# Optimization experiments

Measured on AMD Instinct MI355X. Metric: run time of the kernel, lower is better.

## Reference

```python
"""Hybrid decoder layer (Hymba-style parallel head groups) with DeepNorm post-normalisation.

Per layer i (post-norm, alpha = (2*DEPTH)**0.25):
  h <- LN_a(alpha*h + 0.5*SwiGLU_1(h))                 macaron half-step FFN
  u  = h @ W_in                                         single combined projection, columns split by head group
  att = MoBA block-sparse causal attention (16 heads) with shared T5 relative-position bias
  rw  = RWKV-7 time mixing (16 heads, 64x64 matrix state per head)
  h <- LN_b(alpha*h + concat(att, rw) @ W_out)
  h <- LN_c(alpha*h + 0.5*SwiGLU_2(h))                 macaron half-step FFN
  h <- LN_d(alpha*h + sigmoid(h @ W_g + b_g) * (p[i] @ W_p))   per-layer input embedding

Inputs: x (BATCH, SEQ, D_MODEL), p (DEPTH, BATCH, SEQ, 256), per-layer parameters stacked on a
leading DEPTH axis, one relative-bias table (32, 16) shared by all layers.
Output: (BATCH, SEQ, D_MODEL).
"""
import math
import jax
import jax.numpy as jnp
from jax import lax

D_MODEL = 2048
BATCH = 2
SEQ = 4096
DEPTH = 1

HEAD_DIM = 64
ATT_HEADS = 16
RWKV_HEADS = 16
ATT_WIDTH = ATT_HEADS * HEAD_DIM
RWKV_WIDTH = RWKV_HEADS * HEAD_DIM
MIX_WIDTH = ATT_WIDTH + RWKV_WIDTH
MOBA_BLOCK = 256
MOBA_TOPK = 3
Q_CHUNK = 128
REL_BUCKETS = 32
REL_MAX_DIST = 128
DECAY_LORA = 64
AAA_LORA = 64
GATE_LORA = 160
RWKV_COLS = 3 * RWKV_WIDTH + DECAY_LORA + AAA_LORA + GATE_LORA
IN_COLS = 3 * ATT_WIDTH + RWKV_COLS
D_FF = 5632
PLE_DIM = 256
LN_EPS = 1e-5
GN_EPS = 64e-5
NEG = -1e30
DEEPNORM_ALPHA = (2 * DEPTH) ** 0.25
DEEPNORM_BETA = (8 * DEPTH) ** -0.25


def layer_norm(x, g, b):
    xf = x.astype(jnp.float32)
    mu = xf.mean(-1, keepdims=True)
    var = jnp.square(xf - mu).mean(-1, keepdims=True)
    return (xf - mu) * lax.rsqrt(var + LN_EPS) * g + b


def swiglu(x, w_gate, w_up, w_down):
    return (jax.nn.silu(x @ w_gate) * (x @ w_up)) @ w_down


def rel_bucket(dist):
    max_exact = REL_BUCKETS // 2
    n = jnp.maximum(dist, 0)
    nf = jnp.maximum(n, 1).astype(jnp.float32)
    large = max_exact + (jnp.log(nf / max_exact) / math.log(REL_MAX_DIST / max_exact)
                         * (REL_BUCKETS - max_exact)).astype(jnp.int32)
    large = jnp.minimum(large, REL_BUCKETS - 1)
    return jnp.where(n < max_exact, n, large)


def moba_attention(q, k, v, rel_bias):
    B, H, S, Dh = q.shape
    nb = -(-S // MOBA_BLOCK)
    pad = nb * MOBA_BLOCK - S
    kp = jnp.pad(k, ((0, 0), (0, 0), (0, pad), (0, 0)))
    vp = jnp.pad(v, ((0, 0), (0, 0), (0, pad), (0, 0)))
    k_blk = kp.reshape(B, H, nb, MOBA_BLOCK, Dh)
    v_blk = vp.reshape(B, H, nb, MOBA_BLOCK, Dh)
    k_mean = k_blk.mean(axis=3)
    topk = min(MOBA_TOPK, nb)
    bias_hb = rel_bias.T.astype(jnp.float32)
    head_idx = jnp.arange(H)[None, :, None, None, None]
    offs = jnp.arange(MOBA_BLOCK)
    scale = Dh ** -0.5
    gather = jax.vmap(jax.vmap(lambda blocks, idx: blocks[idx]))

    def chunk(c):
        q0 = c * Q_CHUNK
        qc = lax.dynamic_slice_in_dim(q, q0, Q_CHUNK, axis=2)
        q_pos = q0 + jnp.arange(Q_CHUNK)
        own = q0 // MOBA_BLOCK
        gate = jnp.einsum('bhqd,bhnd->bhqn', qc, k_mean)
        gate = jnp.where(jnp.arange(nb) < own, gate, -jnp.inf)
        _, sel = lax.top_k(gate, topk)
        sel_ok = jnp.arange(topk) < own
        ks = gather(k_blk, sel)
        vs = gather(v_blk, sel)
        s_sel = jnp.einsum('bhqd,bhqnld->bhqnl', qc, ks) * scale
        k_pos_sel = sel[..., None] * MOBA_BLOCK + offs
        b_sel = bias_hb[head_idx, rel_bucket(q_pos[None, None, :, None, None] - k_pos_sel)]
        s_sel = jnp.where(sel_ok[:, None], s_sel + b_sel, NEG)
        k_own = lax.dynamic_slice_in_dim(kp, own * MOBA_BLOCK, MOBA_BLOCK, axis=2)
        v_own = lax.dynamic_slice_in_dim(vp, own * MOBA_BLOCK, MOBA_BLOCK, axis=2)
        dist_own = q_pos[:, None] - (own * MOBA_BLOCK + offs)[None, :]
        s_own = jnp.einsum('bhqd,bhld->bhql', qc, k_own) * scale
        s_own = jnp.where(dist_own >= 0, s_own + bias_hb[:, rel_bucket(dist_own)], NEG)
        n_sel = topk * MOBA_BLOCK
        logits = jnp.concatenate([s_sel.reshape(B, H, Q_CHUNK, n_sel), s_own], axis=-1)
        probs = jax.nn.softmax(logits, axis=-1)
        p_sel = probs[..., :n_sel].reshape(B, H, Q_CHUNK, topk, MOBA_BLOCK)
        p_own = probs[..., n_sel:]
        return (jnp.einsum('bhqnl,bhqnld->bhqd', p_sel, vs)
                + jnp.einsum('bhql,bhld->bhqd', p_own, v_own))

    outs = lax.map(chunk, jnp.arange(S // Q_CHUNK))
    return outs.transpose(1, 2, 0, 3, 4).reshape(B, H, S, Dh)


def rwkv7_time_mix(u, shift_mix, w0, w2, a0, a2, g2, k_k, k_a, r_k, gn_g, gn_b):
    u = u.astype(jnp.float32)
    B, S, _ = u.shape
    H, N, C = RWKV_HEADS, HEAD_DIM, RWKV_WIDTH
    prev = jnp.pad(u, ((0, 0), (1, 0), (0, 0)))[:, :-1]
    u = u + (prev - u) * shift_mix
    r = u[..., 0:C]
    k = u[..., C:2 * C]
    v = u[..., 2 * C:3 * C]
    wd = u[..., 3 * C:3 * C + DECAY_LORA]
    ad = u[..., 3 * C + DECAY_LORA:3 * C + DECAY_LORA + AAA_LORA]
    gd = u[..., 3 * C + DECAY_LORA + AAA_LORA:]
    w_log = -jax.nn.softplus(-(w0 + jnp.tanh(wd) @ w2)) - 0.5
    decay = jnp.exp(-jnp.exp(w_log))
    a = jax.nn.sigmoid(a0 + ad @ a2)
    g = jax.nn.sigmoid(gd) @ g2
    kk = (k * k_k).reshape(B, S, H, N)
    kk = kk / jnp.maximum(jnp.linalg.norm(kk, axis=-1, keepdims=True), 1e-12)
    k = k * (1.0 + (a - 1.0) * k_a)
    hd = lambda t: t.reshape(B, S, H, N)
    r_h, k_h, v_h, w_h, a_h = hd(r), hd(k), hd(v), hd(decay), hd(a)

    def step(state, inp):
        r_t, w_t, k_t, v_t, aa_t, bb_t = inp
        sa = jnp.einsum('bhij,bhj->bhi', state, aa_t)
        state = (state * w_t[:, :, None, :] + sa[..., None] * bb_t[:, :, None, :]
                 + v_t[..., None] * k_t[:, :, None, :])
        return state, jnp.einsum('bhij,bhj->bhi', state, r_t)

    xs = tuple(t.transpose(1, 0, 2, 3) for t in (r_h, w_h, k_h, v_h, -kk, kk * a_h))
    _, ys = lax.scan(step, jnp.zeros((B, H, N, N), jnp.float32), xs)
    y = ys.transpose(1, 0, 2, 3)
    mu = y.mean(-1, keepdims=True)
    var = jnp.square(y - mu).mean(-1, keepdims=True)
    y = ((y - mu) * lax.rsqrt(var + GN_EPS)).reshape(B, S, C) * gn_g + gn_b
    bonus = (r_h * k_h * r_k).sum(-1, keepdims=True) * v_h
    return (y + bonus.reshape(B, S, C)) * g


def setup_inputs(seed: int = 0) -> dict:
    key = jax.random.key(seed)
    ks = iter(jax.random.split(key, 40))
    nrm = lambda shape, s: jax.random.normal(next(ks), shape, jnp.float32) * s
    gain = lambda shape: 1.0 + nrm(shape, 0.02)
    L = DEPTH
    col_scale = jnp.concatenate([
        jnp.ones((2 * ATT_WIDTH,), jnp.float32),
        jnp.full((ATT_WIDTH,), DEEPNORM_BETA, jnp.float32),
        jnp.ones((2 * RWKV_WIDTH,), jnp.float32),
        jnp.full((RWKV_WIDTH,), DEEPNORM_BETA, jnp.float32),
        jnp.ones((DECAY_LORA + AAA_LORA + GATE_LORA,), jnp.float32)])
    return {
        "x": nrm((BATCH, SEQ, D_MODEL), 1.0),
        "p": nrm((DEPTH, BATCH, SEQ, PLE_DIM), 1.0),
        "ffn1_w_gate": nrm((L, D_MODEL, D_FF), D_MODEL ** -0.5),
        "ffn1_w_up": nrm((L, D_MODEL, D_FF), D_MODEL ** -0.5),
        "ffn1_w_down": nrm((L, D_FF, D_MODEL), DEEPNORM_BETA * D_FF ** -0.5),
        "ln1_g": gain((L, D_MODEL)),
        "ln1_b": nrm((L, D_MODEL), 0.02),
        "w_in": nrm((L, D_MODEL, IN_COLS), D_MODEL ** -0.5) * col_scale,
        "rel_bias": nrm((REL_BUCKETS, ATT_HEADS), 0.5),
        "shift_mix": jax.random.uniform(next(ks), (L, RWKV_COLS), jnp.float32),
        "decay_w0": jax.random.uniform(next(ks), (L, RWKV_WIDTH), jnp.float32, -6.0, 1.0),
        "decay_w2": nrm((L, DECAY_LORA, RWKV_WIDTH), 0.5 * DECAY_LORA ** -0.5),
        "a_a0": nrm((L, RWKV_WIDTH), 0.1),
        "a_a2": nrm((L, AAA_LORA, RWKV_WIDTH), 0.5 * AAA_LORA ** -0.5),
        "gate_g2": nrm((L, GATE_LORA, RWKV_WIDTH), GATE_LORA ** -0.5),
        "k_k": 0.85 + nrm((L, RWKV_WIDTH), 0.05),
        "k_a": 1.0 + nrm((L, RWKV_WIDTH), 0.05),
        "r_k": nrm((L, RWKV_HEADS, HEAD_DIM), 0.1),
        "gn_g": gain((L, RWKV_WIDTH)),
        "gn_b": nrm((L, RWKV_WIDTH), 0.02),
        "w_out": nrm((L, MIX_WIDTH, D_MODEL), DEEPNORM_BETA * MIX_WIDTH ** -0.5),
        "ln2_g": gain((L, D_MODEL)),
        "ln2_b": nrm((L, D_MODEL), 0.02),
        "ffn2_w_gate": nrm((L, D_MODEL, D_FF), D_MODEL ** -0.5),
        "ffn2_w_up": nrm((L, D_MODEL, D_FF), D_MODEL ** -0.5),
        "ffn2_w_down": nrm((L, D_FF, D_MODEL), DEEPNORM_BETA * D_FF ** -0.5),
        "ln3_g": gain((L, D_MODEL)),
        "ln3_b": nrm((L, D_MODEL), 0.02),
        "ple_w_up": nrm((L, PLE_DIM, D_MODEL), DEEPNORM_BETA * PLE_DIM ** -0.5),
        "ple_w_gate": nrm((L, D_MODEL, D_MODEL), D_MODEL ** -0.5),
        "ple_b_gate": nrm((L, D_MODEL), 0.02),
        "ln4_g": gain((L, D_MODEL)),
        "ln4_b": nrm((L, D_MODEL), 0.02),
    }


def reference(x, p, ffn1_w_gate, ffn1_w_up, ffn1_w_down, ln1_g, ln1_b, w_in, rel_bias,
              shift_mix, decay_w0, decay_w2, a_a0, a_a2, gate_g2, k_k, k_a, r_k, gn_g, gn_b,
              w_out, ln2_g, ln2_b, ffn2_w_gate, ffn2_w_up, ffn2_w_down, ln3_g, ln3_b,
              ple_w_up, ple_w_gate, ple_b_gate, ln4_g, ln4_b):
    B, S, _ = x.shape
    h = x.astype(jnp.float32)
    alpha = DEEPNORM_ALPHA
    for i in range(DEPTH):
        h = layer_norm(alpha * h + 0.5 * swiglu(h, ffn1_w_gate[i], ffn1_w_up[i], ffn1_w_down[i]),
                       ln1_g[i], ln1_b[i])
        u = (h @ w_in[i]).astype(jnp.float32)
        heads = lambda t: t.reshape(B, S, ATT_HEADS, HEAD_DIM).transpose(0, 2, 1, 3)
        q = heads(u[..., 0:ATT_WIDTH])
        k = heads(u[..., ATT_WIDTH:2 * ATT_WIDTH])
        v = heads(u[..., 2 * ATT_WIDTH:3 * ATT_WIDTH])
        att = moba_attention(q, k, v, rel_bias)
        att = att.transpose(0, 2, 1, 3).reshape(B, S, ATT_WIDTH)
        rw = rwkv7_time_mix(u[..., 3 * ATT_WIDTH:], shift_mix[i], decay_w0[i], decay_w2[i],
                            a_a0[i], a_a2[i], gate_g2[i], k_k[i], k_a[i], r_k[i], gn_g[i], gn_b[i])
        mix = jnp.concatenate([att, rw], axis=-1) @ w_out[i]
        h = layer_norm(alpha * h + mix, ln2_g[i], ln2_b[i])
        h = layer_norm(alpha * h + 0.5 * swiglu(h, ffn2_w_gate[i], ffn2_w_up[i], ffn2_w_down[i]),
                       ln3_g[i], ln3_b[i])
        e = p[i].astype(jnp.float32) @ ple_w_up[i]
        gate = jax.nn.sigmoid(h @ ple_w_gate[i] + ple_b_gate[i])
        h = layer_norm(alpha * h + gate * e, ln4_g[i], ln4_b[i])
    return h.astype(x.dtype)
```

## Files before the change

kernel.hip:

```cpp
#include <hip/hip_runtime.h>
#include <cstdio>
#include <cstdint>
namespace pg8 {
#define PG8_LAS __attribute__((address_space(3)))
typedef unsigned short bf16_t;
typedef short bf16x8 __attribute__((ext_vector_type(8)));
typedef float f32x4 __attribute__((ext_vector_type(4)));
typedef unsigned u32x4 __attribute__((ext_vector_type(4)));
constexpr int BM = 256, BK = 64, HALF = 128, HTB = HALF * BK * 2  , STAGE_BYTES = 8 * HTB, NXCD = 8, WGM = 8;

__host__ __device__ __forceinline__ int lds_byte(int r, int c) { const int st = (r >> 4) * 2 + (c >> 5), rr = r & 15, cc = c & 31, ob = rr * 64 + cc * 2; return st * 1024 + (ob ^ (((ob >> 9) & 1) << 5)); }
__host__ __device__ __forceinline__ void stage_rc(int b, int& R, int& C) { const int st = b / 1024, sb = b % 1024, swz = sb ^ (((sb >> 9) & 1) << 5); R = (st >> 1) * 16 + swz / 64; C = (st & 1) * 32 + (swz % 64) / 2; }
__host__ __device__ __forceinline__ int perm32(int rho) { const int n = rho >> 4, i = rho & 15; return 8 * (i >> 2) + 4 * n + (i & 3); }

struct Unit { int pm, pn; };
struct Gemm { const bf16_t* A; const bf16_t* Bt; int M, N, K; };

struct StaticOrder {
    int nM, nN, nwg, G, c;
    __host__ __device__ void init(int M, int N, int G_, int c_) { nM = M / BM; nN = N / BM; nwg = nM * nN; G = G_; c = c_; }
    __host__ __device__ bool next(int i, Unit& u) const {
        const long L = (long)i * G + c; if (L >= nwg) return false;
        int wgid = (int)L; { const int q = nwg / NXCD, r = nwg % NXCD, xcd = wgid % NXCD, off = wgid / NXCD; wgid = (xcd < r ? xcd * (q + 1) : r * (q + 1) + (xcd - r) * q) + off; }
        const int nig = WGM * nN, gid = wgid / nig, fm = gid * WGM, gsz = (nM - fm) < WGM ? (nM - fm) : WGM;
        u.pm = fm + ((wgid % nig) % gsz); u.pn = (wgid % nig) / gsz; return true;
    }
    __device__ __forceinline__ void a_ready(const Unit&) const {}
    __device__ __forceinline__ void done(const Unit&) const {}
};

__device__ __forceinline__ unsigned cvt_pk_bf16(float lo, float hi) { unsigned r; asm volatile("v_cvt_pk_bf16_f32 %0, %1, %2" : "=v"(r) : "v"(lo), "v"(hi)); return r; }
typedef float f32x2 __attribute__((ext_vector_type(2)));
__device__ __forceinline__ f32x2 gelu_pk(f32x2 v) {
    const f32x2 av = __builtin_elementwise_abs(v), d = av * 0.2316418882f + 1.0f;
    f32x2 t; t.x = __builtin_amdgcn_rcpf(d.x); t.y = __builtin_amdgcn_rcpf(d.y);
    f32x2 q = t * 0.5307027145f + (-0.7265760135f); q = q * t + 0.7107068705f; q = q * t + (-0.142248368f); q = q * t + 0.127414796f; q = q * t;
    const f32x2 s = (v * v) * (-0.72134752044f);
    f32x2 e; e.x = __builtin_amdgcn_exp2f(s.x); e.y = __builtin_amdgcn_exp2f(s.y);
    const f32x2 m = v * (q * e), r = v - m;
    f32x2 o; o.x = v.x < 0.f ? m.x : r.x; o.y = v.y < 0.f ? m.y : r.y; return o;
}

template <int ACT  > struct EpiBf16 {
    static constexpr bool PERM = true, AFTER_DRAIN = false; static_assert(ACT == 0 || ACT == 1, "EpiBf16: ACT is 0 (none) or 1 (gelu_pk)");
    bf16_t* O; int ldc; const float* bias; int split_cols; size_t split_stride; float scale0;
    __device__ __forceinline__ void operator()(const f32x4 (&acc)[2][2][4][2], const Unit& u, int wr, int wc, int fr, int fq) const {
        const int row0 = u.pm * BM + wr * 64 + fr; int colt = u.pn * BM; bf16_t* base = O;
        float sc = 1.f; if (split_cols) { const int t = colt / split_cols; base += (size_t)t * split_stride; colt -= t * split_cols; if (t == 0) sc = scale0; }
        const int col0 = colt + wc * 32 + 8 * fq, bcol0 = u.pn * BM + wc * 32 + 8 * fq;
        f32x4 bv[2][2];
#pragma unroll
        for (int bj = 0; bj < 2; ++bj)
#pragma unroll
            for (int n = 0; n < 2; ++n) bv[bj][n] = bias ? *(const f32x4*)(bias + bcol0 + bj * HALF + 4 * n) : (f32x4){0.f, 0.f, 0.f, 0.f};
#pragma unroll
        for (int ai = 0; ai < 2; ++ai)
#pragma unroll
            for (int m = 0; m < 4; ++m) { bf16_t* rowp = base + (size_t)(row0 + ai * HALF + m * 16) * ldc + col0;
#pragma unroll
                for (int bj = 0; bj < 2; ++bj) { f32x4 v0 = acc[ai][bj][m][0] + bv[bj][0], v1 = acc[ai][bj][m][1] + bv[bj][1];
                    if (ACT == 1) { f32x2 a = gelu_pk((f32x2){v0[0], v0[1]}), b = gelu_pk((f32x2){v0[2], v0[3]}), c = gelu_pk((f32x2){v1[0], v1[1]}), d = gelu_pk((f32x2){v1[2], v1[3]});
                        v0 = (f32x4){a.x, a.y, b.x, b.y}; v1 = (f32x4){c.x, c.y, d.x, d.y}; }
                    v0 = v0 * sc; v1 = v1 * sc; u32x4 w; w.x = cvt_pk_bf16(v0[0], v0[1]); w.y = cvt_pk_bf16(v0[2], v0[3]); w.z = cvt_pk_bf16(v1[0], v1[1]); w.w = cvt_pk_bf16(v1[2], v1[3]);
                    *(u32x4*)(rowp + bj * HALF) = w; } }
    }
};
__device__ __forceinline__ float sigmoid_f(float x) { return __builtin_amdgcn_rcpf(1.0f + __builtin_amdgcn_exp2f(-1.4426950408889634f * x)); }
struct EpiSwiGLU {
    static constexpr bool PERM = true, AFTER_DRAIN = false;
    bf16_t* O; int ldc;
    __device__ __forceinline__ void operator()(const f32x4 (&acc)[2][2][4][2], const Unit& u, int wr, int wc, int fr, int fq) const {
        const int row0 = u.pm * BM + wr * 64 + fr; const int col0 = u.pn * HALF + wc * 32 + 8 * fq;
#pragma unroll
        for (int ai = 0; ai < 2; ++ai)
#pragma unroll
            for (int m = 0; m < 4; ++m) { bf16_t* rowp = O + (size_t)(row0 + ai * HALF + m * 16) * ldc + col0;
                const f32x4 g0 = acc[ai][0][m][0], g1 = acc[ai][0][m][1], u0 = acc[ai][1][m][0], u1 = acc[ai][1][m][1];
                f32x4 h0, h1;
#pragma unroll
                for (int i = 0; i < 4; ++i) { h0[i] = g0[i] * sigmoid_f(g0[i]) * u0[i]; h1[i] = g1[i] * sigmoid_f(g1[i]) * u1[i]; }
                u32x4 w; w.x = cvt_pk_bf16(h0[0], h0[1]); w.y = cvt_pk_bf16(h0[2], h0[3]); w.z = cvt_pk_bf16(h1[0], h1[1]); w.w = cvt_pk_bf16(h1[2], h1[3]);
                *(u32x4*)rowp = w; }
    }
};
struct EpiResid {
    static constexpr bool PERM = false, AFTER_DRAIN = false;
    const float* base; float* out; int ldc; float alpha, s;
    __device__ __forceinline__ void operator()(const f32x4 (&acc)[2][2][4][2], const Unit& u, int wr, int wc, int fr, int fq) const {
        const int col0 = u.pn * BM + wc * 32 + 4 * fq;
#pragma unroll
        for (int ai = 0; ai < 2; ++ai)
#pragma unroll
            for (int m = 0; m < 4; ++m) { const size_t off = (size_t)(u.pm * BM + ai * HALF + wr * 64 + m * 16 + fr) * ldc + col0;
#pragma unroll
                for (int bj = 0; bj < 2; ++bj)
#pragma unroll
                    for (int n = 0; n < 2; ++n) { const f32x4 bs = *(const f32x4*)(base + off + bj * HALF + n * 16);
                        *(f32x4*)(out + off + bj * HALF + n * 16) = bs * alpha + acc[ai][bj][m][n] * s; }
                if (m & 1) asm volatile("" ::: "memory"); }
    }
};
struct EpiPle {
    static constexpr bool PERM = false, AFTER_DRAIN = false;
    const float* base; float* out; const bf16_t* e; const float* bias; int ldc; float alpha;
    __device__ __forceinline__ void operator()(const f32x4 (&acc)[2][2][4][2], const Unit& u, int wr, int wc, int fr, int fq) const {
        typedef unsigned u32x2v __attribute__((ext_vector_type(2)));
        const int col0 = u.pn * BM + wc * 32 + 4 * fq;
        f32x4 bv[2][2];
#pragma unroll
        for (int bj = 0; bj < 2; ++bj)
#pragma unroll
            for (int n = 0; n < 2; ++n) bv[bj][n] = *(const f32x4*)(bias + col0 + bj * HALF + n * 16);
#pragma unroll
        for (int ai = 0; ai < 2; ++ai)
#pragma unroll
            for (int m = 0; m < 4; ++m) { const size_t off = (size_t)(u.pm * BM + ai * HALF + wr * 64 + m * 16 + fr) * ldc + col0;
#pragma unroll
                for (int bj = 0; bj < 2; ++bj)
#pragma unroll
                    for (int n = 0; n < 2; ++n) { const f32x4 bs = *(const f32x4*)(base + off + bj * HALF + n * 16);
                        const u32x2v ew = *(const u32x2v*)(e + off + bj * HALF + n * 16);
                        f32x4 ev; ev[0] = __uint_as_float(ew.x << 16); ev[1] = __uint_as_float(ew.x & 0xffff0000u); ev[2] = __uint_as_float(ew.y << 16); ev[3] = __uint_as_float(ew.y & 0xffff0000u);
                        const f32x4 a = acc[ai][bj][m][n] + bv[bj][n]; f32x4 o;
#pragma unroll
                        for (int i = 0; i < 4; ++i) o[i] = bs[i] * alpha + sigmoid_f(a[i]) * ev[i];
                        *(f32x4*)(out + off + bj * HALF + n * 16) = o; }
                if (m & 1) asm volatile("" ::: "memory"); }
    }
};

struct RowStats { const float* st; float inv_n, eps;
    __device__ __forceinline__ void get(int row, float& mu, float& rstd) const { const float s = st[2 * row], q = st[2 * row + 1]; mu = s * inv_n; const float var = q * inv_n - mu * mu; rstd = __builtin_amdgcn_rsqf(fmaxf(var, 0.f) + eps); } };
template <bool LNB>
struct EpiResidLN {
    static constexpr bool PERM = false, AFTER_DRAIN = false;
    const float* base; float* out; bf16_t* zb; int ldc; float alpha, s; RowStats bst; const float* bg; const float* bb; float* stats_out;
    __device__ __forceinline__ void operator()(const f32x4 (&acc)[2][2][4][2], const Unit& u, int wr, int wc, int fr, int fq) const {
        typedef unsigned u32x2v __attribute__((ext_vector_type(2)));
        const int col0 = u.pn * BM + wc * 32 + 4 * fq;
#pragma unroll
        for (int ai = 0; ai < 2; ++ai)
#pragma unroll
            for (int m = 0; m < 4; ++m) { const int row = u.pm * BM + ai * HALF + wr * 64 + m * 16 + fr; const size_t off = (size_t)row * ldc + col0;
                float mu = 0.f, rstd = 1.f; if (LNB) bst.get(row, mu, rstd);
                float rs = 0.f, rq = 0.f;
#pragma unroll
                for (int bj = 0; bj < 2; ++bj)
#pragma unroll
                    for (int n = 0; n < 2; ++n) { f32x4 bs = *(const f32x4*)(base + off + bj * HALF + n * 16);
                        if (LNB) bs = (bs - mu) * rstd * *(const f32x4*)(bg + col0 + bj * HALF + n * 16) + *(const f32x4*)(bb + col0 + bj * HALF + n * 16);
                        const f32x4 o = bs * alpha + acc[ai][bj][m][n] * s;
                        *(f32x4*)(out + off + bj * HALF + n * 16) = o;
                        u32x2v w; w.x = cvt_pk_bf16(o[0], o[1]); w.y = cvt_pk_bf16(o[2], o[3]); *(u32x2v*)(zb + off + bj * HALF + n * 16) = w;
                        rs += (o[0] + o[1]) + (o[2] + o[3]); rq += (o[0] * o[0] + o[1] * o[1]) + (o[2] * o[2] + o[3] * o[3]); }
                rs += __shfl_xor(rs, 16); rq += __shfl_xor(rq, 16); rs += __shfl_xor(rs, 32); rq += __shfl_xor(rq, 32);
                if (fq == 0) { atomicAdd(stats_out + 2 * row, rs); atomicAdd(stats_out + 2 * row + 1, rq); }
                asm volatile("" ::: "memory"); }
    }
};
struct EpiBf16LN {
    static constexpr bool PERM = true, AFTER_DRAIN = false;
    bf16_t* O; int ldc; RowStats st; const float* c1; const float* c2;
    __device__ __forceinline__ void operator()(const f32x4 (&acc)[2][2][4][2], const Unit& u, int wr, int wc, int fr, int fq) const {
        const int row0 = u.pm * BM + wr * 64 + fr; const int col0 = u.pn * BM + wc * 32 + 8 * fq;
#pragma unroll
        for (int ai = 0; ai < 2; ++ai)
#pragma unroll
            for (int m = 0; m < 4; ++m) { const int row = row0 + ai * HALF + m * 16; bf16_t* rowp = O + (size_t)row * ldc + col0;
                float mu, rstd; st.get(row, mu, rstd); const float rm = rstd * mu;
#pragma unroll
                for (int bj = 0; bj < 2; ++bj) { const float* c1p = c1 + col0 + bj * HALF; const float* c2p = c2 + col0 + bj * HALF;
                    const f32x4 v0 = acc[ai][bj][m][0] * rstd - *(const f32x4*)(c1p) * rm + *(const f32x4*)(c2p), v1 = acc[ai][bj][m][1] * rstd - *(const f32x4*)(c1p + 4) * rm + *(const f32x4*)(c2p + 4);
                    u32x4 w; w.x = cvt_pk_bf16(v0[0], v0[1]); w.y = cvt_pk_bf16(v0[2], v0[3]); w.z = cvt_pk_bf16(v1[0], v1[1]); w.w = cvt_pk_bf16(v1[2], v1[3]);
                    *(u32x4*)(rowp + bj * HALF) = w; }
                asm volatile("" ::: "memory"); }
    }
};
struct EpiSwiGLULN {
    static constexpr bool PERM = true, AFTER_DRAIN = false;
    bf16_t* O; int ldc; RowStats st; const float* c1; const float* c2;
    __device__ __forceinline__ void operator()(const f32x4 (&acc)[2][2][4][2], const Unit& u, int wr, int wc, int fr, int fq) const {
        const int row0 = u.pm * BM + wr * 64 + fr; const int col0 = u.pn * HALF + wc * 32 + 8 * fq; const int ci = u.pn * BM + wc * 32 + 8 * fq;
#pragma unroll
        for (int ai = 0; ai < 2; ++ai)
#pragma unroll
            for (int m = 0; m < 4; ++m) { const int row = row0 + ai * HALF + m * 16; bf16_t* rowp = O + (size_t)row * ldc + col0;
                float mu, rstd; st.get(row, mu, rstd); const float rm = rstd * mu;
                const f32x4 g0 = acc[ai][0][m][0] * rstd - *(const f32x4*)(c1 + ci) * rm + *(const f32x4*)(c2 + ci), g1 = acc[ai][0][m][1] * rstd - *(const f32x4*)(c1 + ci + 4) * rm + *(const f32x4*)(c2 + ci + 4);
                const f32x4 u0 = acc[ai][1][m][0] * rstd - *(const f32x4*)(c1 + ci + HALF) * rm + *(const f32x4*)(c2 + ci + HALF), u1 = acc[ai][1][m][1] * rstd - *(const f32x4*)(c1 + ci + HALF + 4) * rm + *(const f32x4*)(c2 + ci + HALF + 4);
                f32x4 h0, h1;
#pragma unroll
                for (int i = 0; i < 4; ++i) { h0[i] = g0[i] * sigmoid_f(g0[i]) * u0[i]; h1[i] = g1[i] * sigmoid_f(g1[i]) * u1[i]; }
                u32x4 w; w.x = cvt_pk_bf16(h0[0], h0[1]); w.y = cvt_pk_bf16(h0[2], h0[3]); w.z = cvt_pk_bf16(h1[0], h1[1]); w.w = cvt_pk_bf16(h1[2], h1[3]);
                *(u32x4*)rowp = w; asm volatile("" ::: "memory"); }
    }
};
struct EpiPleLN {
    static constexpr bool PERM = false, AFTER_DRAIN = false;
    const float* base; float* out; const bf16_t* e; const float* bias; int ldc; float alpha; RowStats st; const float* bg; const float* bb; const float* c1; const float* c2;
    __device__ __forceinline__ void operator()(const f32x4 (&acc)[2][2][4][2], const Unit& u, int wr, int wc, int fr, int fq) const {
        typedef unsigned u32x2v __attribute__((ext_vector_type(2)));
        const int col0 = u.pn * BM + wc * 32 + 4 * fq;
#pragma unroll
        for (int bj = 0; bj < 2; ++bj)
#pragma unroll
            for (int n = 0; n < 2; ++n) { const int cc = col0 + bj * HALF + n * 16;
                const f32x4 bv = *(const f32x4*)(bias + cc), gv = *(const f32x4*)(bg + cc), bbv = *(const f32x4*)(bb + cc), c1v = *(const f32x4*)(c1 + cc), c2v = *(const f32x4*)(c2 + cc);
#pragma unroll
                for (int ai = 0; ai < 2; ++ai)
#pragma unroll
                    for (int m = 0; m < 4; ++m) { const int row = u.pm * BM + ai * HALF + wr * 64 + m * 16 + fr; const size_t off = (size_t)row * ldc + cc;
                        float mu, rstd; st.get(row, mu, rstd); const float rm = rstd * mu;
                        const f32x4 bs = (*(const f32x4*)(base + off) - mu) * rstd * gv + bbv;
                        const u32x2v ew = *(const u32x2v*)(e + off);
                        f32x4 ev; ev[0] = __uint_as_float(ew.x << 16); ev[1] = __uint_as_float(ew.x & 0xffff0000u); ev[2] = __uint_as_float(ew.y << 16); ev[3] = __uint_as_float(ew.y & 0xffff0000u);
                        const f32x4 a = acc[ai][bj][m][n] * rstd - c1v * rm + c2v + bv; f32x4 o;
#pragma unroll
                        for (int i = 0; i < 4; ++i) o[i] = bs[i] * alpha + sigmoid_f(a[i]) * ev[i];
                        *(f32x4*)(out + off) = o; }
                asm volatile("" ::: "memory"); }
    }
};

struct EpiResidLNip {
    static constexpr bool PERM = false, AFTER_DRAIN = false;
    float* io; bf16_t* zb; float* st; const float* gb; int ldc, nrows; float alpha, s, inv_n, eps;
    __device__ __forceinline__ void operator()(const f32x4 (&acc)[2][2][4][2], const Unit& u, int wr, int wc, int fr, int fq) const {
        typedef unsigned u32x2v __attribute__((ext_vector_type(2)));
        const int col0 = u.pn * BM + wc * 32 + 4 * fq;
#pragma unroll
        for (int ai = 0; ai < 2; ++ai)
#pragma unroll
            for (int m = 0; m < 4; ++m) { const int row = u.pm * BM + ai * HALF + wr * 64 + m * 16 + fr; const size_t off = (size_t)row * ldc + col0;
                const float sm = st[2 * row], sq = st[2 * row + 1]; const float mu = sm * inv_n; const float rstd = __builtin_amdgcn_rsqf(fmaxf(sq * inv_n - mu * mu, 0.f) + eps);
                float rs = 0.f, rq = 0.f;
#pragma unroll
                for (int bj = 0; bj < 2; ++bj)
#pragma unroll
                    for (int n = 0; n < 2; ++n) { const int cc = col0 + bj * HALF + n * 16; f32x4 bs = *(const f32x4*)(io + off + bj * HALF + n * 16);
                        bs = (bs - mu) * rstd * *(const f32x4*)(gb + cc) + *(const f32x4*)(gb + ldc + cc);
                        const f32x4 o = bs * alpha + acc[ai][bj][m][n] * s;
                        *(f32x4*)(io + off + bj * HALF + n * 16) = o;
                        u32x2v w; w.x = cvt_pk_bf16(o[0], o[1]); w.y = cvt_pk_bf16(o[2], o[3]); *(u32x2v*)(zb + off + bj * HALF + n * 16) = w;
                        rs += (o[0] + o[1]) + (o[2] + o[3]); rq += (o[0] * o[0] + o[1] * o[1]) + (o[2] * o[2] + o[3] * o[3]); }
                rs += __shfl_xor(rs, 16); rq += __shfl_xor(rq, 16); rs += __shfl_xor(rs, 32); rq += __shfl_xor(rq, 32);
                if (fq == 0) { atomicAdd(st + 2 * nrows + 2 * row, rs); atomicAdd(st + 2 * nrows + 2 * row + 1, rq); }
                asm volatile("" ::: "memory"); }
    }
};
template <class Epi, class Sched, bool ALIGN_EPI = false, bool SP2 = false>
__device__ __forceinline__ void gemm_phase(PG8_LAS unsigned char* lds, const Gemm g, const Sched& S, const Epi& E) {
    const int tid = threadIdx.x, wid = __builtin_amdgcn_readfirstlane(tid >> 6), lane = tid & 63, wr = wid >> 2, wc = wid & 3, fr = lane & 15, fq = lane >> 4;
    const int K = g.K, nt = K / BK;
    unsigned voffA[2], voffB[2];
#pragma unroll
    for (int i = 0; i < 2; ++i) { int R, C; stage_rc(tid * 16 + i * 8192, R, C); const int Rb = Epi::PERM ? ((R & ~31) + perm32(R & 31)) : R;
        voffA[i] = (unsigned)(R * K + C) * 2u; voffB[i] = (unsigned)(Rb * K + C) * 2u; }
    const size_t kstep = (size_t)(BK * 2);
    const size_t hstep = (size_t)HALF * K * 2;
    const size_t tstep = 2 * hstep;
    const unsigned ldsw = (unsigned)wid * 1024u;
    const int aoff = lds_byte(wr * 64 + fr, fq * 8), boff = lds_byte(wc * 32 + fr, fq * 8);
#define PG8_SA(b, h) (((b) * 2 + (h)) * HTB)
#define PG8_SB(b, h) ((4 + (b) * 2 + (h)) * HTB)
#define PG8_STAGE(bufoff, gbase, voff) do { _Pragma("unroll") for (int _i = 0; _i < 2; ++_i) \
        __builtin_amdgcn_global_load_lds((const unsigned*)((const char*)(gbase) + (voff)[_i]), (PG8_LAS unsigned*)(lds + (bufoff) + ldsw + _i * 8192), 16, 0, 0); } while (0)
#define PG8_LDA(dst, b, h) do { _Pragma("unroll") for (int m = 0; m < 4; ++m) _Pragma("unroll") for (int k = 0; k < 2; ++k) dst[m][k] = *(const PG8_LAS bf16x8*)(lds + PG8_SA(b, h) + aoff + m * 2048 + k * 1024); } while (0)
#define PG8_LDB(dst, b, h) do { _Pragma("unroll") for (int n = 0; n < 2; ++n) _Pragma("unroll") for (int k = 0; k < 2; ++k) dst[n][k] = *(const PG8_LAS bf16x8*)(lds + PG8_SB(b, h) + boff + n * 2048 + k * 1024); } while (0)
#define PG8_MMA(ai, bj, At, Bt) do { __builtin_amdgcn_s_setprio(1); _Pragma("unroll") for (int m = 0; m < 4; ++m) _Pragma("unroll") for (int n = 0; n < 2; ++n) _Pragma("unroll") for (int k = 0; k < 2; ++k) \
        acc[ai][bj][m][n] = __builtin_amdgcn_mfma_f32_16x16x32_bf16(Bt[n][k], At[m][k], acc[ai][bj][m][n], 0, 0, 0); __builtin_amdgcn_s_setprio(0); } while (0)
#define PG8_WAIT_V(n) asm volatile("s_waitcnt vmcnt(" #n ")" ::: "memory")
#define PG8_WAIT_L(n) asm volatile("s_waitcnt lgkmcnt(" #n ")" ::: "memory")
#define PG8_BAR __builtin_amdgcn_s_barrier()
#define PG8_SCHED __builtin_amdgcn_sched_barrier(0)
    Unit cur, nxt; int ui = 0;
    if (!S.next(0, cur)) return;
    f32x4 acc[2][2][4][2];
#pragma unroll
    for (int a = 0; a < 2; ++a)
#pragma unroll
        for (int b = 0; b < 2; ++b)
#pragma unroll
            for (int m = 0; m < 4; ++m)
#pragma unroll
                for (int n = 0; n < 2; ++n) acc[a][b][m][n] = (f32x4){0.f, 0.f, 0.f, 0.f};
    bf16x8 At[4][2], B0[2][2], B1[2][2];
    const char* cA = (const char*)g.A + (size_t)cur.pm * tstep; const char* cB = (const char*)g.Bt + (size_t)cur.pn * tstep;
    S.a_ready(cur);
    if constexpr (SP2) {
        PG8_STAGE(PG8_SB(0, 0), cB, voffB); PG8_STAGE(PG8_SB(0, 1), cB + hstep, voffB); PG8_STAGE(PG8_SA(0, 0), cA, voffA); PG8_STAGE(PG8_SA(0, 1), cA + hstep, voffA);
        if (wr == 1) PG8_BAR;
        PG8_WAIT_V(2); PG8_BAR;
        PG8_STAGE(PG8_SB(1, 0), cB + kstep, voffB); PG8_STAGE(PG8_SA(1, 0), cA + kstep, voffA); PG8_STAGE(PG8_SB(1, 1), cB + hstep + kstep, voffB);
        PG8_WAIT_V(6); PG8_BAR;
    } else {
        PG8_STAGE(PG8_SB(0, 0), cB, voffB); PG8_STAGE(PG8_SA(0, 0), cA, voffA); PG8_STAGE(PG8_SB(0, 1), cB + hstep, voffB); PG8_STAGE(PG8_SA(0, 1), cA + hstep, voffA);
        if (wr == 1) PG8_BAR;
        PG8_WAIT_V(4); PG8_BAR;
        PG8_STAGE(PG8_SB(1, 0), cB + kstep, voffB); PG8_STAGE(PG8_SA(1, 0), cA + kstep, voffA); PG8_STAGE(PG8_SB(1, 1), cB + hstep + kstep, voffB);
        PG8_WAIT_V(6); PG8_BAR;
    }
    for (;;) {
        const bool has_next = S.next(ui + 1, nxt);
        const char* nA = has_next ? (const char*)g.A + (size_t)nxt.pm * tstep : cA; const char* nB = has_next ? (const char*)g.Bt + (size_t)nxt.pn * tstep : cB;
        for (int t = 0; t < nt; t += 2) {
            const bool last = (t == nt - 2);
            const char* a1 = cA + (size_t)(t + 1) * kstep;
            const char* a2 = last ? nA : cA + (size_t)(t + 2) * kstep; const char* b2 = last ? nB : cB + (size_t)(t + 2) * kstep;
            const char* a3 = a2 + kstep; const char* b3 = b2 + kstep;
            if (last && has_next) S.a_ready(nxt);
            if constexpr (SP2) {
            PG8_LDB(B0, 0, 0); PG8_LDB(B1, 0, 1); PG8_SCHED; PG8_LDA(At, 0, 0); PG8_STAGE(PG8_SA(1, 1), a1 + hstep, voffA);
            PG8_WAIT_V(8); PG8_WAIT_L(0); PG8_BAR; PG8_MMA(0, 0, At, B0); PG8_MMA(0, 1, At, B1); PG8_BAR; PG8_SCHED;
            PG8_LDA(At, 0, 1); PG8_STAGE(PG8_SB(0, 0), b2, voffB); PG8_STAGE(PG8_SB(0, 1), b2 + hstep, voffB); PG8_STAGE(PG8_SA(0, 0), a2, voffA);
            PG8_WAIT_V(8); PG8_WAIT_L(0); PG8_BAR; PG8_MMA(1, 0, At, B0); PG8_MMA(1, 1, At, B1); PG8_BAR; PG8_SCHED;
            PG8_LDB(B0, 1, 0); PG8_LDB(B1, 1, 1); PG8_SCHED; PG8_LDA(At, 1, 0); PG8_STAGE(PG8_SA(0, 1), a2 + hstep, voffA);
            PG8_WAIT_V(8); PG8_WAIT_L(0); PG8_BAR; PG8_MMA(0, 0, At, B0); PG8_MMA(0, 1, At, B1); PG8_BAR; PG8_SCHED;
            PG8_LDA(At, 1, 1); PG8_STAGE(PG8_SB(1, 0), b3, voffB); PG8_STAGE(PG8_SB(1, 1), b3 + hstep, voffB); PG8_STAGE(PG8_SA(1, 0), a3, voffA);
            PG8_WAIT_V(8); PG8_WAIT_L(0); PG8_BAR; PG8_MMA(1, 0, At, B0); PG8_MMA(1, 1, At, B1); PG8_BAR; PG8_SCHED;
            } else {
            PG8_LDB(B0, 0, 0); PG8_SCHED; PG8_LDA(At, 0, 0); PG8_STAGE(PG8_SA(1, 1), a1 + hstep, voffA);
            PG8_WAIT_L(8); PG8_BAR; PG8_WAIT_L(0); PG8_MMA(0, 0, At, B0); PG8_BAR; PG8_SCHED;
            PG8_LDB(B1, 0, 1); PG8_STAGE(PG8_SB(0, 0), b2, voffB);
            PG8_BAR; PG8_WAIT_L(0); PG8_MMA(0, 1, At, B1); PG8_BAR;
            PG8_LDA(At, 0, 1); PG8_STAGE(PG8_SA(0, 0), a2, voffA);
            PG8_BAR; PG8_WAIT_L(0); PG8_MMA(1, 0, At, B0); PG8_BAR; PG8_SCHED;
            PG8_STAGE(PG8_SB(0, 1), b2 + hstep, voffB);
            PG8_WAIT_V(6); PG8_BAR; PG8_MMA(1, 1, At, B1); PG8_BAR;
            PG8_LDB(B0, 1, 0); PG8_SCHED; PG8_LDA(At, 1, 0); PG8_STAGE(PG8_SA(0, 1), a2 + hstep, voffA);
            PG8_WAIT_L(8); PG8_BAR; PG8_WAIT_L(0); PG8_MMA(0, 0, At, B0); PG8_BAR; PG8_SCHED;
            PG8_LDB(B1, 1, 1); PG8_STAGE(PG8_SB(1, 0), b3, voffB);
            PG8_BAR; PG8_WAIT_L(0); PG8_MMA(0, 1, At, B1); PG8_BAR;
            PG8_LDA(At, 1, 1); PG8_STAGE(PG8_SA(1, 0), a3, voffA);
            PG8_BAR; PG8_WAIT_L(0); PG8_MMA(1, 0, At, B0); PG8_BAR; PG8_SCHED;
            PG8_STAGE(PG8_SB(1, 1), b3 + hstep, voffB);
            PG8_WAIT_V(6); PG8_BAR; PG8_MMA(1, 1, At, B1); PG8_BAR;
            }
        }
        if constexpr (ALIGN_EPI) { if (wr == 0) PG8_BAR; }
        if constexpr (!Epi::AFTER_DRAIN) { E(acc, cur, wr, wc, fr, fq); S.done(cur); }
        if (!has_next) break;
#pragma unroll
        for (int a = 0; a < 2; ++a)
#pragma unroll
            for (int b = 0; b < 2; ++b)
#pragma unroll
                for (int m = 0; m < 4; ++m)
#pragma unroll
                    for (int n = 0; n < 2; ++n) acc[a][b][m][n] = (f32x4){0.f, 0.f, 0.f, 0.f};
        cur = nxt; cA = nA; cB = nB; ++ui;
        if constexpr (ALIGN_EPI) { if (wr == 1) PG8_BAR; }
    }
    PG8_WAIT_V(0);
    if constexpr (!ALIGN_EPI) { if (wr == 0) PG8_BAR; }
    PG8_BAR;
    if constexpr (Epi::AFTER_DRAIN) { E.fused(acc, cur, wr, wc, fr, fq, lds, wid, lane); S.done(cur); }
#undef PG8_SA
#undef PG8_SB
#undef PG8_STAGE
#undef PG8_LDA
#undef PG8_LDB
#undef PG8_MMA
#undef PG8_WAIT_V
#undef PG8_WAIT_L
#undef PG8_BAR
#undef PG8_SCHED
}
}

constexpr int NWAVES = 8, NT = NWAVES * 64;
constexpr int BATCH = 2, SEQ = 4096, DM = 2048, M = BATCH * SEQ;
constexpr int DFF = 5632, NGU = 2 * DFF;
constexpr int INC = 6432, INP = 6656;
constexpr int AW = 1024, RW = 1024, NH = 16, HD = 64;
constexpr int PLE = 256;
constexpr int UQ = 0, UK = 1024, UV = 2048, UR = 3072;
constexpr float LN_EPS = 1e-5f, GN_EPS = 64e-5f;
constexpr float ALPHA = 1.189207115002721f;
constexpr float LOG2E = 1.4426950408889634f;

constexpr size_t MiB = 1u << 20;
constexpr size_t WS_CTL = 0, CTL_ZERO_BYTES = 1 * MiB;
constexpr size_t WS_WGU = 2 * MiB;
constexpr size_t WS_WD = 46 * MiB;
constexpr size_t WS_WIN = 68 * MiB;
constexpr size_t WS_WOUT = 94 * MiB;
constexpr size_t WS_WPG = 102 * MiB;
constexpr size_t WS_WPU = 110 * MiB;
constexpr size_t WS_SMALL = 111 * MiB;
constexpr size_t WS_XB = 112 * MiB;
constexpr size_t WS_BIG = 144 * MiB;
constexpr size_t WS_MIX = 248 * MiB;
constexpr size_t WS_SCAN = 280 * MiB;
constexpr size_t WS_F2 = 312 * MiB;
constexpr size_t WS_PB = 392 * MiB;
constexpr size_t WS_END = 396 * MiB;
constexpr size_t SM_W2T = 0, SM_A2T = 131072, SM_G2T = 262144, SM_KMEAN = 655360;
constexpr size_t WS_BONUS = 1 * MiB;
static_assert(SM_G2T + 1024 * 192 * 2 <= SM_KMEAN && SM_KMEAN + 2 * 16 * 16 * 64 * 2 <= MiB, "small map");
constexpr int CW_TMO = 0, CW_BAR = 4096, CW_QUEUE = 8192;
constexpr size_t WS_STATS = 65536, WS_CVEC = 262144, WS_GB = 425984;
static_assert(WS_STATS + 3 * 2 * (size_t)M * 4 <= WS_CVEC && WS_CVEC + 2 * (size_t)(INP + NGU + DM) * 4 <= CTL_ZERO_BYTES, "control region map");

constexpr int RING_BYTES = 131072;
constexpr int LDSCTL_OFF = RING_BYTES, MISC_OFF = LDSCTL_OFF + 320;
constexpr int LDS_BYTES = 147456;

#define GAS __attribute__((address_space(1)))
#define LAS __attribute__((address_space(3)))
typedef unsigned short bf16;
typedef unsigned v4u __attribute__((ext_vector_type(4)));
typedef unsigned v2u __attribute__((ext_vector_type(2)));
typedef float f32x4 __attribute__((ext_vector_type(4)));
typedef float f32x16 __attribute__((ext_vector_type(16)));
typedef short bf16x8 __attribute__((ext_vector_type(8)));
typedef short s16x4 __attribute__((ext_vector_type(4)));
typedef GAS unsigned gu32;
#define RLX_AGENT __ATOMIC_RELAXED, __HIP_MEMORY_SCOPE_AGENT
#define LDS_WAIT() asm volatile("s_waitcnt lgkmcnt(0)" ::: "memory")
#define VM_WAIT() asm volatile("s_waitcnt vmcnt(0)" ::: "memory")
__device__ __forceinline__ unsigned f2bf(float f) { unsigned u = __builtin_bit_cast(unsigned, f); return (u + 0x7fffu + ((u >> 16) & 1u)) >> 16; }
__device__ __forceinline__ unsigned pk2(float lo, float hi) { return f2bf(lo) | (f2bf(hi) << 16); }
__device__ __forceinline__ float bf2f(unsigned short b) { return __uint_as_float((unsigned)b << 16); }
__device__ __forceinline__ float bflo(unsigned w) { return __uint_as_float(w << 16); }
__device__ __forceinline__ float bfhi(unsigned w) { return __uint_as_float(w & 0xffff0000u); }

#define XB_TMO      128
#define XB_XCNT(j)  (256  + 64 * (j))
#define XB_XSUB(j)  (1280 + 64 * (j))
#define XB_XGEN(j)  (2304 + 64 * (j))
#define XB_TOP      3328
#define XB_TOPGEN   3392
#define XCD_BAR_WORDS 3456
#define XB_SPIN_CAP (1u << 18)
__device__ __forceinline__ unsigned xb_ld(unsigned* p)              { return __hip_atomic_load(p, __ATOMIC_RELAXED, __HIP_MEMORY_SCOPE_AGENT); }
__device__ __forceinline__ unsigned xb_add(unsigned* p, unsigned v) { return __hip_atomic_fetch_add(p, v, __ATOMIC_RELAXED, __HIP_MEMORY_SCOPE_AGENT); }
__device__ __forceinline__ unsigned xb_xcc_id() { return (unsigned)__builtin_amdgcn_s_getreg((3 << 11) | 20) & 0xFu; }
#define XB_SPIN(cond, bar) do { unsigned _sp = 0; while (cond) { __builtin_amdgcn_s_sleep(1); \
    if ((++_sp & 255u) == 0u) { if (xb_ld(&(bar)[XB_TMO])) break; if (_sp > XB_SPIN_CAP) { atomicAdd(&(bar)[XB_TMO], 1u); break; } } } } while (0)
struct XcdBarrier { unsigned* bar; unsigned x; volatile LAS unsigned* st; };
__device__ __forceinline__ XcdBarrier xcd_barrier_post(unsigned* bar, volatile LAS unsigned* st) {
    XcdBarrier b; b.bar = bar; b.x = xb_xcc_id(); b.st = st;
    if (threadIdx.x == 0) (void)xb_add(&bar[XB_XCNT(b.x)], 1u);
    return b;
}
__device__ __forceinline__ void xcd_barrier_complete(unsigned* bar, unsigned x, unsigned& nloc, unsigned& nx) {
    const unsigned G = gridDim.x * gridDim.y * gridDim.z;
    unsigned sum, cnt, mine, sp = 0u;
    for (;;) {
        sum = 0u; cnt = 0u; mine = 0u;
#pragma unroll
        for (unsigned j = 0; j < 16; ++j) { const unsigned c = xb_ld(&bar[XB_XCNT(j)]); sum += c; cnt += (c > 0u) ? 1u : 0u; mine = (j == x) ? c : mine; }
        if (sum == G) break;
        __builtin_amdgcn_s_sleep(1);
        if ((++sp & 255u) == 0u) { if (xb_ld(&bar[XB_TMO])) break; if (sp > XB_SPIN_CAP) { atomicAdd(&bar[XB_TMO], 1u); break; } }
    }
    nloc = mine > 0u ? mine : 1u; nx = cnt > 0u ? cnt : 1u;
}
__device__ __forceinline__ void xcd_barrier(const XcdBarrier& b) {
    asm volatile("s_waitcnt vmcnt(0)" ::: "memory");
    __syncthreads();
    if (threadIdx.x == 0) {
        unsigned* bar = b.bar;
        __builtin_amdgcn_s_waitcnt(0);
        unsigned nloc = b.st[0], nx = b.st[1];
        if (nloc == 0u) { xcd_barrier_complete(bar, b.x, nloc, nx); b.st[0] = nloc; b.st[1] = nx; }
        const unsigned old = xb_add(&bar[XB_XSUB(b.x)], 1u);
        const unsigned gen = old / nloc;
        if (old + 1u == (gen + 1u) * nloc) {
            __builtin_amdgcn_fence(__ATOMIC_RELEASE, "agent");
            asm volatile("s_waitcnt vmcnt(0)" ::: "memory");
            const unsigned og = xb_add(&bar[XB_TOP], 1u);
            const unsigned tg = og / nx;
            if (og + 1u == (tg + 1u) * nx) xb_add(&bar[XB_TOPGEN], 1u);
            else XB_SPIN(xb_ld(&bar[XB_TOPGEN]) == tg, bar);
            __builtin_amdgcn_fence(__ATOMIC_ACQUIRE, "agent");
            xb_add(&bar[XB_XGEN(b.x)], 1u);
            asm volatile("s_waitcnt vmcnt(0)" ::: "memory");
        } else {
            XB_SPIN(xb_ld(&bar[XB_XGEN(b.x)]) == gen, bar);
            __builtin_amdgcn_fence(__ATOMIC_ACQUIRE, "agent");
            asm volatile("s_waitcnt vmcnt(0)" ::: "memory");
        }
    }
    __syncthreads();
}

struct Args { const float* in[33]; float* out; unsigned char* ws; int ph_lo, ph_hi; };
struct Frame {
    LAS unsigned char* lds;
    int tid, lane, wave, G, bid;
    const float* const* in;
    float* hz;
    unsigned char* ws;
};
__device__ __forceinline__ float wave_sum(float v) {
#pragma unroll
    for (int o = 1; o < 64; o <<= 1) v += __shfl_xor(v, o);
    return v;
}
__device__ __forceinline__ unsigned cvtpk(float lo, float hi) { typedef float f2 __attribute__((ext_vector_type(2))); typedef __bf16 b2 __attribute__((ext_vector_type(2))); f2 v = {lo, hi}; b2 b = __builtin_convertvector(v, b2); return __builtin_bit_cast(unsigned, b); }
__device__ __forceinline__ float swapmax(float m) { auto rr = __builtin_amdgcn_permlane32_swap(__float_as_uint(m), __float_as_uint(m), false, false); return fmaxf(__uint_as_float(rr[0]), __uint_as_float(rr[1])); }
__device__ __forceinline__ float swapsum(float m) { auto rr = __builtin_amdgcn_permlane32_swap(__float_as_uint(m), __float_as_uint(m), false, false); return __uint_as_float(rr[0]) + __uint_as_float(rr[1]); }

struct TrItem { f32x4 v[8]; };
__device__ __forceinline__ void tr_load(TrItem& T, const float* W, int Kvalid, int N, int k0, int n0, int lane) {
#pragma unroll
    for (int i = 0; i < 8; ++i) { const int kk = (lane >> 3) + 8 * i; T.v[i] = (f32x4){0.f, 0.f, 0.f, 0.f}; if (k0 + kk < Kvalid) T.v[i] = *(const GAS f32x4*)(W + (size_t)(k0 + kk) * N + n0 + 4 * (lane & 7)); }
}
template <bool LNF>
__device__ __forceinline__ void tr_store(const TrItem& T, bf16* WT, int ldo, int orow0, LAS float* scr, int k0, int lane, const float* gk, const float* bk, float* c1, float* c2) {
#pragma unroll
    for (int i = 0; i < 8; ++i) { const int kk = (lane >> 3) + 8 * i; LAS float* d = scr + kk * 33 + 4 * (lane & 7); d[0] = T.v[i][0]; d[1] = T.v[i][1]; d[2] = T.v[i][2]; d[3] = T.v[i][3]; }
    LDS_WAIT(); asm volatile("" ::: "memory");
    const int c = lane & 7;
    float gg[8], bb[8];
    if (LNF) { const f32x4 g0 = *(const GAS f32x4*)(gk + k0 + 8 * c), g1 = *(const GAS f32x4*)(gk + k0 + 8 * c + 4), b0 = *(const GAS f32x4*)(bk + k0 + 8 * c), b1 = *(const GAS f32x4*)(bk + k0 + 8 * c + 4);
#pragma unroll
        for (int i = 0; i < 4; ++i) { gg[i] = g0[i]; gg[4 + i] = g1[i]; bb[i] = b0[i]; bb[4 + i] = b1[i]; } }
#pragma unroll
    for (int j = 0; j < 4; ++j) { const int n = (lane >> 3) + 8 * j; const LAS float* s = scr + (8 * c) * 33 + n;
        float w[8];
#pragma unroll
        for (int i = 0; i < 8; ++i) w[i] = s[i * 33];
        float s1 = 0.f, s2 = 0.f;
        if (LNF) {
#pragma unroll
            for (int i = 0; i < 8; ++i) { s2 += bb[i] * w[i]; w[i] *= gg[i]; } }
        v4u o; o.x = pk2(w[0], w[1]); o.y = pk2(w[2], w[3]); o.z = pk2(w[4], w[5]); o.w = pk2(w[6], w[7]);
        *(GAS v4u*)(WT + (size_t)(orow0 + n) * ldo + k0 + 8 * c) = o;
        if (LNF) { s1 = (bflo(o.x) + bfhi(o.x)) + (bflo(o.y) + bfhi(o.y)) + (bflo(o.z) + bfhi(o.z)) + (bflo(o.w) + bfhi(o.w));
            s1 += __shfl_xor(s1, 1); s2 += __shfl_xor(s2, 1); s1 += __shfl_xor(s1, 2); s2 += __shfl_xor(s2, 2); s1 += __shfl_xor(s1, 4); s2 += __shfl_xor(s2, 4);
            if (c == 0) { atomicAdd(c1 + orow0 + n, s1); atomicAdd(c2 + orow0 + n, s2); } } }
    LDS_WAIT(); asm volatile("" ::: "memory");
}
template <bool LNF = false>
__device__ __forceinline__ void transpose_job(Frame& F, const float* W, int Kvalid, int Kpad, int N, bf16* WT, int ldo, int mode, int& base, const float* gk = nullptr, const float* bk = nullptr, float* c1 = nullptr, float* c2 = nullptr, int wrank = -1, int wcount = 0) {
    LAS float* scr = (LAS float*)(F.lds + F.wave * 16384);
    const int gw = (wrank >= 0) ? wrank : F.bid * NWAVES + F.wave, NGW = (wrank >= 0) ? wcount : F.G * NWAVES;
    const int nblk = N / 32, items = (Kpad / 64) * nblk;
    const int first = (gw - base % NGW + NGW) % NGW;
#define TR_DECODE(it, k0_, n0_, orow_) const int k0_ = 64 * ((it) / nblk), n0_ = 32 * ((it) % nblk), orow_ = (mode == 0) ? n0_ : ((n0_ >> 7) * 256 + (mode == 2 ? 128 : 0) + (n0_ & 127))
    TrItem A, B;
    int it = first;
    if (it < items) { TR_DECODE(it, k0, n0, orow); (void)orow; tr_load(A, W, Kvalid, N, k0, n0, F.lane); }
    while (it < items) {
        { const int nx = it + NGW; if (nx < items) { TR_DECODE(nx, k1, n1, orow1); (void)orow1; tr_load(B, W, Kvalid, N, k1, n1, F.lane); }
          TR_DECODE(it, k0, n0, orow); (void)n0; tr_store<LNF>(A, WT, ldo, orow, scr, k0, F.lane, gk, bk, c1, c2); it = nx; }
        if (it >= items) break;
        { const int nx = it + NGW; if (nx < items) { TR_DECODE(nx, k1, n1, orow1); (void)orow1; tr_load(A, W, Kvalid, N, k1, n1, F.lane); }
          TR_DECODE(it, k0, n0, orow); (void)n0; tr_store<LNF>(B, WT, ldo, orow, scr, k0, F.lane, gk, bk, c1, c2); it = nx; }
    }
#undef TR_DECODE
    base += items;
}
__device__ __forceinline__ void convert_bf16(Frame& F, const float* src, bf16* dst, size_t n) {
    const size_t gt = (size_t)F.bid * NT + F.tid, NGT = (size_t)F.G * NT, n8 = n / 8;
    for (size_t i = gt; i < n8; i += 4 * NGT) { f32x4 a[4], b[4];
#pragma unroll
        for (int u = 0; u < 4; ++u) if (i + u * NGT < n8) { a[u] = *(const GAS f32x4*)(src + (i + u * NGT) * 8); b[u] = *(const GAS f32x4*)(src + (i + u * NGT) * 8 + 4); }
#pragma unroll
        for (int u = 0; u < 4; ++u) if (i + u * NGT < n8) { v4u o; o.x = pk2(a[u][0], a[u][1]); o.y = pk2(a[u][2], a[u][3]); o.z = pk2(b[u][0], b[u][1]); o.w = pk2(b[u][2], b[u][3]); *(GAS v4u*)(dst + (i + u * NGT) * 8) = o; } }
}
template <bool LNF>
__device__ __forceinline__ void ffn_weights(Frame& F, int gi, int ui, int di, bf16* Wgu_dst, bf16* Wd_dst, int& base, const float* gk = nullptr, const float* bk = nullptr, float* c1 = nullptr, float* c2 = nullptr, int wrank = -1, int wcount = 0) {
    transpose_job<LNF>(F, F.in[gi], DM, DM, DFF, Wgu_dst, DM, 1, base, gk, bk, c1, c2, wrank, wcount);
    transpose_job<LNF>(F, F.in[ui], DM, DM, DFF, Wgu_dst, DM, 2, base, gk, bk, c1, c2, wrank, wcount);
    transpose_job<false>(F, F.in[di], DFF, DFF, DM, Wd_dst, DFF, 0, base, nullptr, nullptr, nullptr, nullptr, wrank, wcount);
}

template <bool WRITE_BF16>
__device__ __forceinline__ void ln_phase(Frame& F, float* hz, const float* g, const float* b, bf16* hb) {
    const int gw = F.bid * NWAVES + F.wave, NGW = F.G * NWAVES;
    f32x4 gv[8], bv[8];
#pragma unroll
    for (int j = 0; j < 8; ++j) { gv[j] = *(const GAS f32x4*)(g + F.lane * 4 + 256 * j); bv[j] = *(const GAS f32x4*)(b + F.lane * 4 + 256 * j); }
    for (int m = gw; m < M; m += NGW) {
        GAS f32x4* xr = (GAS f32x4*)(hz + (size_t)m * DM) + F.lane;
        f32x4 v[8]; float s = 0.f;
#pragma unroll
        for (int j = 0; j < 8; ++j) { v[j] = xr[64 * j]; s += (v[j][0] + v[j][1]) + (v[j][2] + v[j][3]); }
        const float mean = wave_sum(s) * (1.f / DM); float s2 = 0.f;
#pragma unroll
        for (int j = 0; j < 8; ++j) { v[j] = v[j] - mean; s2 += (v[j][0] * v[j][0] + v[j][1] * v[j][1]) + (v[j][2] * v[j][2] + v[j][3] * v[j][3]); }
        const float rstd = 1.f / sqrtf(wave_sum(s2) * (1.f / DM) + LN_EPS);
#pragma unroll
        for (int j = 0; j < 8; ++j) { v[j] = v[j] * rstd * gv[j] + bv[j]; xr[64 * j] = v[j]; }
        if (WRITE_BF16) { GAS v2u* o8 = (GAS v2u*)(hb + (size_t)m * DM) + F.lane;
#pragma unroll
            for (int j = 0; j < 8; ++j) { v2u w; w.x = pk2(v[j][0], v[j][1]); w.y = pk2(v[j][2], v[j][3]); o8[64 * j] = w; } }
    }
}

__device__ __forceinline__ int crow(int r, int hi) { return (r & 3) + 8 * (r >> 2) + 4 * hi; }
__device__ __forceinline__ float red32(float v) {
#pragma unroll
    for (int o = 1; o < 32; o <<= 1) v += __shfl_xor(v, o);
    return v;
}
__device__ __forceinline__ void kmean_tasks(Frame& F) {
    const bf16* ub = (const bf16*)(F.ws + WS_BIG); bf16* km = (bf16*)(F.ws + WS_SMALL + SM_KMEAN);
    if (F.wave >= 2) return;
    for (int task = F.bid * 2 + F.wave; task < BATCH * 16 * NH; task += F.G * 2) {
        const int b = task >> 8, blk = (task >> 4) & 15, h = task & 15;
        const int par = F.lane >> 5, dp = F.lane & 31;
        const GAS unsigned* p = (const GAS unsigned*)(ub + (size_t)(b * SEQ + blk * 256 + par) * INP + UK + h * HD) + dp;
        float lo[16], hi_[16];
#pragma unroll
        for (int u = 0; u < 16; ++u) { lo[u] = 0.f; hi_[u] = 0.f; }
#pragma unroll 1
        for (int i = 0; i < 128; i += 16) {
            unsigned wv[16];
#pragma unroll
            for (int u = 0; u < 16; ++u) wv[u] = p[(size_t)(2 * (i + u)) * (INP / 2)];
#pragma unroll
            for (int u = 0; u < 16; ++u) { lo[u] += bflo(wv[u]); hi_[u] += bfhi(wv[u]); }
        }
        float sl = 0.f, sh = 0.f;
#pragma unroll
        for (int u = 0; u < 16; ++u) { sl += lo[u]; sh += hi_[u]; }
        sl += __shfl_xor(sl, 32); sh += __shfl_xor(sh, 32);
        if (par == 0) *(GAS unsigned*)(km + ((b * NH + h) * 16 + blk) * HD + 2 * dp) = pk2(sl * (1.f / 256.f), sh * (1.f / 256.f));
    }
}
__device__ __forceinline__ void shifted4(const bf16* ucol  , bool first_is_seq_start, float mix, float (&o)[4]) {
    float pv = first_is_seq_start ? 0.f : bf2f(*(ucol - INP));
#pragma unroll
    for (int i = 0; i < 4; ++i) { const float c = bf2f(ucol[(size_t)i * INP]); o[i] = c + (pv - c) * mix; pv = c; }
}
constexpr int PA_W = 0, PA_A = 4608, PA_G = 9216, PA_PITCH = 144, PG_PITCH = 400;
__device__ __forceinline__ void prep_tile(Frame& F, int tile) {
    const bf16* ub = (const bf16*)(F.ws + WS_BIG);
    const int m0 = tile * 32;
    const float* shift_mix = F.in[9];
    LAS unsigned char* L = F.lds;
    for (int idx = F.tid; idx < 32 * 288; idx += NT) {
        const int t = idx / 288, k = idx - t * 288, m = m0 + t;
        const bf16* up = ub + (size_t)m * INP + UR + 3072 + k;
        const float cur = bf2f(*up), prev = ((m & (SEQ - 1)) == 0) ? 0.f : bf2f(*(up - INP));
        const float us = cur + (prev - cur) * shift_mix[3072 + k];
        if (k < 64) { const float e2 = __expf(2.f * us); *(LAS bf16*)(L + PA_W + t * PA_PITCH + k * 2) = (bf16)f2bf(1.f - 2.f / (e2 + 1.f)); }
        else if (k < 128) *(LAS bf16*)(L + PA_A + t * PA_PITCH + (k - 64) * 2) = (bf16)f2bf(us);
        else *(LAS bf16*)(L + PA_G + t * PG_PITCH + (k - 128) * 2) = (bf16)f2bf(1.f / (1.f + __expf(-us)));
    }
    for (int idx = F.tid; idx < 32 * 32; idx += NT) *(LAS bf16*)(L + PA_G + (idx >> 5) * PG_PITCH + (160 + (idx & 31)) * 2) = 0;
    __syncthreads();
    const bf16* w2t = (const bf16*)(F.ws + WS_SMALL + SM_W2T); const bf16* a2t = (const bf16*)(F.ws + WS_SMALL + SM_A2T); const bf16* g2t = (const bf16*)(F.ws + WS_SMALL + SM_G2T);
    const float *w0 = F.in[10], *a0 = F.in[12], *k_k = F.in[15], *k_a = F.in[16], *r_k = F.in[17];
    bf16* SR = (bf16*)(F.ws + WS_SCAN); bf16* SE = SR + (size_t)M * RW; bf16* SKP = SE + (size_t)M * RW; bf16* SV = SKP + (size_t)M * RW;
    bf16* SKK = SV + (size_t)M * RW; bf16* SBB = SKK + (size_t)M * RW; bf16* SGG = SBB + (size_t)M * RW;
    float* bonus = (float*)(F.ws + WS_BONUS);
    const int r32 = F.lane & 31, hi = F.lane >> 5;
    const bool seq0 = (m0 & (SEQ - 1)) == 0;
    for (int hp = 0; hp < 2; ++hp) {
        const int head = 2 * F.wave + hp;
        float n2[16], bon[16];
#pragma unroll
        for (int r = 0; r < 16; ++r) { n2[r] = 0.f; bon[r] = 0.f; }
        for (int nt = 0; nt < 2; ++nt) {
            const int c = head * 64 + 32 * nt + r32;
            f32x16 accA = {};
#pragma unroll
            for (int ks = 0; ks < 4; ++ks) { const bf16x8 af = *(const LAS bf16x8*)(L + PA_A + r32 * PA_PITCH + (16 * ks + 8 * hi) * 2); const bf16x8 bfr = *(const GAS bf16x8*)(a2t + c * 64 + 16 * ks + 8 * hi);
                accA = __builtin_amdgcn_mfma_f32_32x32x16_bf16(af, bfr, accA, 0, 0, 0); }
            const float a0c = a0[c], kkc = k_k[c], kac = k_a[c], rkc = r_k[c], mixr = shift_mix[c], mixk = shift_mix[1024 + c];
#pragma unroll
            for (int g = 0; g < 4; ++g) { const int tb = 8 * g + 4 * hi; float rr[4], kr[4];
                shifted4(ub + (size_t)(m0 + tb) * INP + UR + c, seq0 && tb == 0, mixr, rr);
                shifted4(ub + (size_t)(m0 + tb) * INP + UR + 1024 + c, seq0 && tb == 0, mixk, kr);
#pragma unroll
                for (int i = 0; i < 4; ++i) { const int r = 4 * g + i; const float a = 1.f / (1.f + __expf(-(a0c + accA[r])));
                    const float kq = kr[i] * kkc; n2[r] += kq * kq; bon[r] += rr[i] * kr[i] * (1.f + (a - 1.f) * kac) * rkc; } }
        }
        float inv[16];
#pragma unroll
        for (int r = 0; r < 16; ++r) { const float s = red32(n2[r]); inv[r] = 1.f / fmaxf(sqrtf(s), 1e-12f); bon[r] = red32(bon[r]); }
        if (r32 == 0) {
#pragma unroll
            for (int r = 0; r < 16; ++r) bonus[(size_t)(m0 + crow(r, hi)) * NH + head] = bon[r]; }
        for (int nt = 0; nt < 2; ++nt) {
            const int c = head * 64 + 32 * nt + r32;
            f32x16 accA = {}, accW = {}, accG = {};
#pragma unroll
            for (int ks = 0; ks < 4; ++ks) { const bf16x8 af = *(const LAS bf16x8*)(L + PA_A + r32 * PA_PITCH + (16 * ks + 8 * hi) * 2); const bf16x8 bfr = *(const GAS bf16x8*)(a2t + c * 64 + 16 * ks + 8 * hi);
                accA = __builtin_amdgcn_mfma_f32_32x32x16_bf16(af, bfr, accA, 0, 0, 0);
                const bf16x8 wf = *(const LAS bf16x8*)(L + PA_W + r32 * PA_PITCH + (16 * ks + 8 * hi) * 2); const bf16x8 bw = *(const GAS bf16x8*)(w2t + c * 64 + 16 * ks + 8 * hi);
                accW = __builtin_amdgcn_mfma_f32_32x32x16_bf16(wf, bw, accW, 0, 0, 0); }
#pragma unroll
            for (int ks = 0; ks < 12; ++ks) { const bf16x8 gf = *(const LAS bf16x8*)(L + PA_G + r32 * PG_PITCH + (16 * ks + 8 * hi) * 2); const bf16x8 bg = *(const GAS bf16x8*)(g2t + c * 192 + 16 * ks + 8 * hi);
                accG = __builtin_amdgcn_mfma_f32_32x32x16_bf16(gf, bg, accG, 0, 0, 0); }
            const float a0c = a0[c], w0c = w0[c], kkc = k_k[c], kac = k_a[c], mixr = shift_mix[c], mixk = shift_mix[1024 + c], mixv = shift_mix[2048 + c];
#pragma unroll
            for (int g = 0; g < 4; ++g) { const int tb = 8 * g + 4 * hi; float rr[4], kr[4], vr[4];
                shifted4(ub + (size_t)(m0 + tb) * INP + UR + c, seq0 && tb == 0, mixr, rr);
                shifted4(ub + (size_t)(m0 + tb) * INP + UR + 1024 + c, seq0 && tb == 0, mixk, kr);
                shifted4(ub + (size_t)(m0 + tb) * INP + UR + 2048 + c, seq0 && tb == 0, mixv, vr);
#pragma unroll
                for (int i = 0; i < 4; ++i) { const int r = 4 * g + i; const size_t o = (size_t)(m0 + tb + i) * RW + c;
                    const float a = 1.f / (1.f + __expf(-(a0c + accA[r])));
                    const float x = -(w0c + accW[r]);
                    const float sp = fmaxf(x, 0.f) + __logf(1.f + __expf(-fabsf(x)));
                    const float e = __expf(-sp - 0.5f);
                    const float kk = kr[i] * kkc * inv[r], kp = kr[i] * (1.f + (a - 1.f) * kac);
                    SR[o] = (bf16)f2bf(rr[i]); SE[o] = (bf16)f2bf(e); SKP[o] = (bf16)f2bf(kp); SV[o] = (bf16)f2bf(vr[i]);
                    SKK[o] = (bf16)f2bf(kk); SBB[o] = (bf16)f2bf(kk * a); SGG[o] = (bf16)f2bf(accG[r]); } }
        }
    }
    __syncthreads();
}

__device__ __forceinline__ s16x4 vtr(const LAS unsigned char* p) { typedef short v4i16_t __attribute__((ext_vector_type(4))); return __builtin_bit_cast(s16x4, __builtin_amdgcn_ds_read_tr16_b64_v4i16((LAS v4i16_t*)p)); }
constexpr int CP = 144, CMB = 64 * CP;
enum { C_AT = 0, C_BT, C_KT, C_RT, C_BP, C_KP, C_VV, C_Q0, C_Q1, C_X0, C_X1, C_AK, C_BR, C_KR, C_NSLOT };
static_assert(C_NSLOT * CMB <= RING_BYTES, "chunk pre-pass LDS");
constexpr int C_SMALL = 132096;
constexpr size_t CH_UNIT = 32768, CH_TT = 0, CH_PT = 8192, CH_HT = 16384, CH_YV = 24576;
__device__ __forceinline__ bf16x8 trfrag(const LAS unsigned char* Mt, int k0, int c0, int lane) {
    const LAS unsigned char* p = Mt + (k0 + 8 * (lane >> 5) + ((lane & 15) >> 2)) * CP + (c0 + 16 * ((lane >> 4) & 1) + 4 * (lane & 3)) * 2;
    const s16x4 lo = vtr(p), hh = vtr(p + 4 * CP);
    return (bf16x8){lo[0], lo[1], lo[2], lo[3], hh[0], hh[1], hh[2], hh[3]};
}
template <bool A_TR, bool B_TR>
__device__ __forceinline__ f32x16 tile_mm(const LAS unsigned char* A, int r0, const LAS unsigned char* B, int c0, f32x16 acc, int lane) {
    const int r32 = lane & 31, hi = lane >> 5;
#pragma unroll
    for (int ks = 0; ks < 4; ++ks) {
        const bf16x8 af = A_TR ? trfrag(A, 16 * ks, r0, lane) : *(const LAS bf16x8*)(A + (r0 + r32) * CP + (16 * ks + 8 * hi) * 2);
        const bf16x8 bf = B_TR ? trfrag(B, 16 * ks, c0, lane) : *(const LAS bf16x8*)(B + (c0 + r32) * CP + (16 * ks + 8 * hi) * 2);
        acc = __builtin_amdgcn_mfma_f32_32x32x16_bf16(af, bf, acc, 0, 0, 0);
    }
    return acc;
}
__device__ __forceinline__ void tile_store_lds(LAS unsigned char* Z, int r0, int c0, const f32x16& v, int lane) {
    const int r32 = lane & 31, hi = lane >> 5;
#pragma unroll
    for (int r = 0; r < 16; ++r) *(LAS bf16*)(Z + (r0 + crow(r, hi)) * CP + (c0 + r32) * 2) = (bf16)f2bf(v[r]);
}
__device__ __forceinline__ void tile_store_glb_t(bf16* G, int r0, int c0, const f32x16& v, int lane) {
    const int r32 = lane & 31, hi = lane >> 5;
#pragma unroll
    for (int g = 0; g < 4; ++g) { v2u w; w.x = pk2(v[4 * g], v[4 * g + 1]); w.y = pk2(v[4 * g + 2], v[4 * g + 3]);
        *(GAS v2u*)(G + (size_t)(c0 + r32) * 64 + r0 + 8 * g + 4 * hi) = w; }
}
constexpr int RAW_R = C_AT, RAW_K = C_BT, RAW_V = C_KT, RAW_E = C_RT, RAW_KK = C_BP, RAW_BB = C_KP, RAW_KP = C_VV, ACT_W = C_Q0, ACT_A = C_Q1, ACT_G = C_X0;
constexpr int GPITCH = 400, C_PART = C_SMALL + 2048 + 256;
static_assert(64 * GPITCH <= 3 * CMB, "gate activations fit three slots");
constexpr size_t VG_UNIT = 16384, VG_VS = 0, VG_GG = 8192;
#define LBAR() do { asm volatile("s_waitcnt lgkmcnt(0)" ::: "memory"); __builtin_amdgcn_s_barrier(); asm volatile("" ::: "memory"); } while (0)
#ifndef DUP_U1
#define DUP_U1 1
#endif
#ifndef DUP_U2
#define DUP_U2 1
#endif
#ifndef DUP_S1
#define DUP_S1 1
#endif
#ifndef DUP_S3
#define DUP_S3 1
#endif
#ifndef DUP_S4
#define DUP_S4 1
#endif
#ifndef DUP_S5
#define DUP_S5 1
#endif
__device__ __forceinline__ void chunk_prepass(Frame& F, int unit) {
    const int bh = unit >> 6, c = unit & 63, b = bh >> 4, h = bh & 15;
    const size_t m0 = (size_t)b * SEQ + (size_t)c * 64;
    const bf16* ub = (const bf16*)(F.ws + WS_BIG);
    LAS unsigned char* L = F.lds;
    LAS float* totals = (LAS float*)(L + C_SMALL); LAS float* gend = totals + 512; LAS float* part = (LAS float*)(L + C_PART);
    bf16* CH = (bf16*)(F.ws + WS_WGU + (size_t)unit * CH_UNIT);
    bf16* VG = (bf16*)(F.ws + WS_SCAN + (size_t)unit * VG_UNIT);
    const int lane = F.lane, w = F.wave, r32 = lane & 31, hi = lane >> 5;
    const float* shift_mix = F.in[9];
_Pragma("unroll 1") for (int rep_ = 0; rep_ < DUP_U1; ++rep_)
    {
        const int p = F.tid & 31, t16 = F.tid >> 5;
        const GAS unsigned* ubase = (const GAS unsigned*)(ub + m0 * INP + UR);
        const int prev0 = (c == 0) ? 0 : -(INP / 2);
        unsigned cu[4][3], pv[4][3];
#pragma unroll
        for (int pass = 0; pass < 4; ++pass) { const int t = t16 + 16 * pass; const int ro = t * (INP / 2), rp = (t == 0) ? prev0 : ro - (INP / 2);
#pragma unroll
            for (int a = 0; a < 3; ++a) { const int co = (a * 1024 + h * HD) / 2 + p; cu[pass][a] = ubase[ro + co]; pv[pass][a] = ubase[rp + co]; } }
        float mx[3][2];
#pragma unroll
        for (int a = 0; a < 3; ++a) { mx[a][0] = shift_mix[a * 1024 + h * HD + 2 * p]; mx[a][1] = shift_mix[a * 1024 + h * HD + 2 * p + 1]; }
#pragma unroll 1
        for (int half = 0; half < 2; ++half) {
            unsigned cl[9], pl[9];
#pragma unroll
            for (int n = 0; n < 9; ++n) { const int idx = F.tid + NT * (9 * half + n), t = idx / 144, pp = idx - 144 * t; const int ro = t * (INP / 2), rp = (t == 0) ? prev0 : ro - (INP / 2);
                cl[n] = ubase[ro + 1536 + pp]; pl[n] = ubase[rp + 1536 + pp]; }
            if (half == 0) {
#pragma unroll
                for (int pass = 0; pass < 4; ++pass) { const int t = t16 + 16 * pass; const bool first = (c == 0 && t == 0);
#pragma unroll
                    for (int a = 0; a < 3; ++a) { const unsigned cu_ = cu[pass][a], pv_ = first ? 0u : pv[pass][a];
                        const float lo = bflo(cu_) + (bflo(pv_) - bflo(cu_)) * mx[a][0], hi_ = bfhi(cu_) + (bfhi(pv_) - bfhi(cu_)) * mx[a][1];
                        *(LAS unsigned*)(L + (a == 0 ? RAW_R : a == 1 ? RAW_K : RAW_V) * CMB + t * CP + p * 4) = cvtpk(lo, hi_); } } }
#pragma unroll
            for (int n = 0; n < 9; ++n) { const int idx = F.tid + NT * (9 * half + n), t = idx / 144, pp = idx - 144 * t; const bool first = (c == 0 && t == 0);
                const unsigned cu_ = cl[n], pv_ = first ? 0u : pl[n];
                const float m0_ = shift_mix[3072 + 2 * pp], m1_ = shift_mix[3072 + 2 * pp + 1];
                float lo = bflo(cu_) + (bflo(pv_) - bflo(cu_)) * m0_, hi_ = bfhi(cu_) + (bfhi(pv_) - bfhi(cu_)) * m1_;
                if (pp < 32) { lo = 1.f - 2.f / (__expf(2.f * lo) + 1.f); hi_ = 1.f - 2.f / (__expf(2.f * hi_) + 1.f); *(LAS unsigned*)(L + ACT_W * CMB + t * CP + pp * 4) = cvtpk(lo, hi_); }
                else if (pp < 64) *(LAS unsigned*)(L + ACT_A * CMB + t * CP + (pp - 32) * 4) = cvtpk(lo, hi_);
                else { lo = 1.f / (1.f + __expf(-lo)); hi_ = 1.f / (1.f + __expf(-hi_)); *(LAS unsigned*)(L + ACT_G * CMB + t * GPITCH + (pp - 64) * 4) = cvtpk(lo, hi_); } }
        }
        for (int idx = F.tid; idx < 64 * 16; idx += NT) *(LAS unsigned*)(L + ACT_G * CMB + (idx >> 4) * GPITCH + (80 + (idx & 15)) * 4) = 0u;
        LBAR();
    }
_Pragma("unroll 1") for (int rep_ = 0; rep_ < DUP_U2; ++rep_)
    {
        const int tr = (w >> 1) & 1, tc = w & 1, t = 32 * tc + r32;
        const bf16* w2t = (const bf16*)(F.ws + WS_SMALL + SM_W2T); const bf16* a2t = (const bf16*)(F.ws + WS_SMALL + SM_A2T); const bf16* g2t = (const bf16*)(F.ws + WS_SMALL + SM_G2T);
        float a_[16], kq_[16];
        if (w < 4) {
            f32x16 accW = {}, accA = {};
#pragma unroll
            for (int ks = 0; ks < 4; ++ks) { const bf16x8 bw = *(const LAS bf16x8*)(L + ACT_W * CMB + t * CP + (16 * ks + 8 * hi) * 2), ba = *(const LAS bf16x8*)(L + ACT_A * CMB + t * CP + (16 * ks + 8 * hi) * 2);
                const bf16x8 aw = *(const GAS bf16x8*)(w2t + (h * HD + 32 * tr + r32) * 64 + 16 * ks + 8 * hi), aa = *(const GAS bf16x8*)(a2t + (h * HD + 32 * tr + r32) * 64 + 16 * ks + 8 * hi);
                accW = __builtin_amdgcn_mfma_f32_32x32x16_bf16(aw, bw, accW, 0, 0, 0); accA = __builtin_amdgcn_mfma_f32_32x32x16_bf16(aa, ba, accA, 0, 0, 0); }
            const float *w0 = F.in[10], *a0 = F.in[12], *k_k = F.in[15], *k_a = F.in[16], *r_k = F.in[17];
            float n2 = 0.f, bon = 0.f;
#pragma unroll
            for (int g = 0; g < 4; ++g) { const int jb = 32 * tr + 8 * g + 4 * hi;
                const v2u rw_ = *(const LAS v2u*)(L + RAW_R * CMB + t * CP + jb * 2), kw_ = *(const LAS v2u*)(L + RAW_K * CMB + t * CP + jb * 2);
                const float rr[4] = {bflo(rw_.x), bfhi(rw_.x), bflo(rw_.y), bfhi(rw_.y)}, kr[4] = {bflo(kw_.x), bfhi(kw_.x), bflo(kw_.y), bfhi(kw_.y)};
                const f32x4 w0v = *(const GAS f32x4*)(w0 + h * HD + jb), a0v = *(const GAS f32x4*)(a0 + h * HD + jb), kkv = *(const GAS f32x4*)(k_k + h * HD + jb), kav = *(const GAS f32x4*)(k_a + h * HD + jb), rkv = *(const GAS f32x4*)(r_k + h * HD + jb);
                float e4[4], kp4[4];
#pragma unroll
                for (int i = 0; i < 4; ++i) { const int r = 4 * g + i;
                    const float a = 1.f / (1.f + __expf(-(a0v[i] + accA[r])));
                    const float x = -(w0v[i] + accW[r]); const float sp = fmaxf(x, 0.f) + __logf(1.f + __expf(-fabsf(x)));
                    e4[i] = __expf(-sp - 0.5f);
                    const float kq = kr[i] * kkv[i]; kp4[i] = kr[i] * (1.f + (a - 1.f) * kav[i]);
                    n2 += kq * kq; bon += rr[i] * kp4[i] * rkv[i]; a_[r] = a; kq_[r] = kq; }
                v2u ew, kw2; ew.x = cvtpk(e4[0], e4[1]); ew.y = cvtpk(e4[2], e4[3]); kw2.x = cvtpk(kp4[0], kp4[1]); kw2.y = cvtpk(kp4[2], kp4[3]);
                *(LAS v2u*)(L + RAW_E * CMB + t * CP + jb * 2) = ew; *(LAS v2u*)(L + RAW_KP * CMB + t * CP + jb * 2) = kw2; }
            n2 = swapsum(n2); bon = swapsum(bon);
            if (hi == 0) { part[tr * 64 + t] = n2; part[128 + tr * 64 + t] = bon; }
        } else {
            f32x16 accG = {};
#pragma unroll
            for (int ks = 0; ks < 12; ++ks) { const bf16x8 bg = *(const LAS bf16x8*)(L + ACT_G * CMB + t * GPITCH + (16 * ks + 8 * hi) * 2);
                const bf16x8 ag = *(const GAS bf16x8*)(g2t + (h * HD + 32 * tr + r32) * 192 + 16 * ks + 8 * hi);
                accG = __builtin_amdgcn_mfma_f32_32x32x16_bf16(ag, bg, accG, 0, 0, 0); }
            tile_store_glb_t(VG + VG_GG / 2, 32 * tr, 32 * tc, accG, lane);
        }
        LBAR();
        if (w < 4) {
            const float n2t = part[t] + part[64 + t], bont = part[128 + t] + part[192 + t];
            const float inv = 1.f / fmaxf(sqrtf(n2t), 1e-12f);
            if (tr == 0 && hi == 0) ((float*)(F.ws + WS_BONUS))[(m0 + t) * NH + h] = bont;
#pragma unroll
            for (int g = 0; g < 4; ++g) { const int jb = 32 * tr + 8 * g + 4 * hi; float kk4[4], bb4[4];
#pragma unroll
                for (int i = 0; i < 4; ++i) { kk4[i] = kq_[4 * g + i] * inv; bb4[i] = kk4[i] * a_[4 * g + i]; }
                v2u kw_, bw_; kw_.x = cvtpk(kk4[0], kk4[1]); kw_.y = cvtpk(kk4[2], kk4[3]); bw_.x = cvtpk(bb4[0], bb4[1]); bw_.y = cvtpk(bb4[2], bb4[3]);
                *(LAS v2u*)(L + RAW_KK * CMB + t * CP + jb * 2) = kw_; *(LAS v2u*)(L + RAW_BB * CMB + t * CP + jb * 2) = bw_; }
        }
        LBAR();
    }
    {
        const int j = F.tid & 63, tg = F.tid >> 6;
        float r_[8], e_[8], kp_[8], v_[8], kk_[8], bb_[8];
#pragma unroll
        for (int i = 0; i < 8; ++i) { const int o = (8 * tg + i) * CP + j * 2;
            r_[i] = bf2f(*(const LAS bf16*)(L + RAW_R * CMB + o)); e_[i] = bf2f(*(const LAS bf16*)(L + RAW_E * CMB + o)); kp_[i] = bf2f(*(const LAS bf16*)(L + RAW_KP * CMB + o));
            v_[i] = bf2f(*(const LAS bf16*)(L + RAW_V * CMB + o)); kk_[i] = bf2f(*(const LAS bf16*)(L + RAW_KK * CMB + o)); bb_[i] = bf2f(*(const LAS bf16*)(L + RAW_BB * CMB + o)); }
        float cs[8]; cs[0] = e_[0];
#pragma unroll
        for (int i = 1; i < 8; ++i) cs[i] = cs[i - 1] + e_[i];
        totals[tg * 64 + j] = cs[7];
        LBAR();
        float pre = 0.f, tot = 0.f;
#pragma unroll
        for (int g = 0; g < 8; ++g) { const float t_ = totals[g * 64 + j]; tot += t_; if (g < tg) pre += t_; }
        if (tg == 0) gend[j] = __expf(-tot);
#pragma unroll
        for (int i = 0; i < 8; ++i) { const int t = 8 * tg + i; const float ct = pre + cs[i];
            const float Gt = __expf(-ct), Gp = __expf(-(ct - e_[i])), iG = __expf(ct), gE = __expf(ct - tot);
            const int o = t * CP + j * 2;
            *(LAS bf16*)(L + C_AT * CMB + o) = (bf16)f2bf(-kk_[i] * Gp);
            *(LAS bf16*)(L + C_BT * CMB + o) = (bf16)f2bf(bb_[i] * iG);
            *(LAS bf16*)(L + C_KT * CMB + o) = (bf16)f2bf(kp_[i] * iG);
            *(LAS bf16*)(L + C_RT * CMB + o) = (bf16)f2bf(r_[i] * Gt);
            *(LAS bf16*)(L + C_BP * CMB + o) = (bf16)f2bf(bb_[i] * gE);
            *(LAS bf16*)(L + C_KP * CMB + o) = (bf16)f2bf(kp_[i] * gE);
            *(LAS bf16*)(L + C_VV * CMB + o) = (bf16)f2bf(v_[i]);
            *(LAS bf16*)(L + C_X0 * CMB + o) = (t == j) ? (bf16)0x3f80 : (bf16)0;
            VG[VG_VS / 2 + t * 64 + j] = (bf16)f2bf(v_[i]); }
        LBAR();
    }
_Pragma("unroll 1") for (int rep_ = 0; rep_ < DUP_S1; ++rep_)
    {
        const int p = w >> 1, tr = w & 1;
        const LAS unsigned char* A = L + ((p & 1) ? C_KT : C_BT) * CMB; const LAS unsigned char* B = L + ((p >> 1) ? C_RT : C_AT) * CMB;
        LAS unsigned char* Z = L + (p == 0 ? C_Q0 : p == 1 ? C_AK : p == 2 ? C_BR : C_KR) * CMB;
#pragma unroll
        for (int tc = 0; tc < 2; ++tc) { f32x16 acc = {};
            if (tr <= tc) { acc = tile_mm<false, false>(A, 32 * tr, B, 32 * tc, acc, lane);
#pragma unroll
                for (int r = 0; r < 16; ++r) { const int s_ = 32 * tr + crow(r, hi), t_ = 32 * tc + r32; const bool keep = (p < 2) ? (s_ < t_) : (s_ <= t_); acc[r] = keep ? acc[r] : 0.f; } }
            tile_store_lds(Z, 32 * tr, 32 * tc, acc, lane); }
        LBAR();
    }
    {
        const int tr = (w >> 1) & 1, tc = w & 1; f32x16 xacc = {};
        if (w < 4 && tr == tc) {
#pragma unroll
            for (int r = 0; r < 16; ++r) xacc[r] = (crow(r, hi) == r32) ? 1.f : 0.f; }
#pragma unroll 1
        for (int k = 0; k < 6; ++k) {
            const LAS unsigned char* Xc = L + ((k & 1) ? C_X1 : C_X0) * CMB; const LAS unsigned char* Qc = L + ((k & 1) ? C_Q1 : C_Q0) * CMB;
            LAS unsigned char* Xn = L + ((k & 1) ? C_X0 : C_X1) * CMB; LAS unsigned char* Qn = L + ((k & 1) ? C_Q0 : C_Q1) * CMB;
            if (w < 4) { if (tr <= tc) xacc = tile_mm<false, true>(Xc, 32 * tr, Qc, 32 * tc, xacc, lane);
                tile_store_lds(Xn, 32 * tr, 32 * tc, xacc, lane); }
            else if (k < 5) { f32x16 q = {}; if (tr <= tc) q = tile_mm<false, true>(Qc, 32 * tr, Qc, 32 * tc, q, lane);
                tile_store_lds(Qn, 32 * tr, 32 * tc, q, lane); }
            LBAR();
        }
    }
_Pragma("unroll 1") for (int rep_ = 0; rep_ < DUP_S3; ++rep_)
    {
        const int tr = (w >> 1) & 1, tc = w & 1; f32x16 acc = {};
        if (w < 4) { acc = tile_mm<true, true>(L + C_AT * CMB, 32 * tr, L + C_X0 * CMB, 32 * tc, acc, lane); tile_store_lds(L + C_BT * CMB, 32 * tr, 32 * tc, acc, lane); }
        else { if (tr <= tc) acc = tile_mm<false, true>(L + C_AK * CMB, 32 * tr, L + C_X0 * CMB, 32 * tc, acc, lane); tile_store_lds(L + C_KT * CMB, 32 * tr, 32 * tc, acc, lane); }
        LBAR();
    }
_Pragma("unroll 1") for (int rep_ = 0; rep_ < DUP_S4; ++rep_)
    {
        const int p = w >> 1, tr = w & 1;
        const LAS unsigned char* A = L + ((p & 1) ? C_KT : C_BT) * CMB; const LAS unsigned char* B = L + ((p >> 1) ? C_BR : C_BP) * CMB;
#pragma unroll
        for (int tc = 0; tc < 2; ++tc) { f32x16 acc = {};
            acc = tile_mm<false, true>(A, 32 * tr, B, 32 * tc, acc, lane);
            if (p == 0) {
#pragma unroll
                for (int r = 0; r < 16; ++r) if (32 * tr + crow(r, hi) == 32 * tc + r32) acc[r] += gend[32 * tc + r32];
                tile_store_glb_t(CH + CH_TT / 2, 32 * tr, 32 * tc, acc, lane);
            } else if (p == 1) {
#pragma unroll
                for (int r = 0; r < 16; ++r) acc[r] += bf2f(*(const LAS bf16*)(L + C_KP * CMB + (32 * tr + crow(r, hi)) * CP + (32 * tc + r32) * 2));
                tile_store_lds(L + C_Q0 * CMB, 32 * tr, 32 * tc, acc, lane);
            } else if (p == 2) {
#pragma unroll
                for (int g = 0; g < 4; ++g) { const v2u rw_ = *(const LAS v2u*)(L + C_RT * CMB + (32 * tc + r32) * CP + (32 * tr + 8 * g + 4 * hi) * 2);
                    acc[4 * g] += bflo(rw_.x); acc[4 * g + 1] += bfhi(rw_.x); acc[4 * g + 2] += bflo(rw_.y); acc[4 * g + 3] += bfhi(rw_.y); }
                tile_store_glb_t(CH + CH_PT / 2, 32 * tr, 32 * tc, acc, lane);
            } else {
#pragma unroll
                for (int r = 0; r < 16; ++r) acc[r] += bf2f(*(const LAS bf16*)(L + C_KR * CMB + (32 * tr + crow(r, hi)) * CP + (32 * tc + r32) * 2));
                tile_store_lds(L + C_Q1 * CMB, 32 * tr, 32 * tc, acc, lane);
            } }
        LBAR();
    }
_Pragma("unroll 1") for (int rep_ = 0; rep_ < DUP_S5; ++rep_)
    {
        const int tr = (w >> 1) & 1, tc = w & 1; f32x16 acc = {};
        acc = tile_mm<true, true>(L + C_VV * CMB, 32 * tr, L + ((w < 4) ? C_Q0 : C_Q1) * CMB, 32 * tc, acc, lane);
        tile_store_glb_t(CH + ((w < 4) ? CH_HT : CH_YV) / 2, 32 * tr, 32 * tc, acc, lane);
        LBAR();
    }
}
constexpr int CS_DATA = 2 * CMB, CS_DSZ = 6 * CMB, CS_GPART = CS_DATA + 2 * CS_DSZ;
static_assert(CS_GPART + 2048 <= RING_BYTES, "chunk scan LDS");
__device__ __forceinline__ void chunk_scan(Frame& F, int bh) {
    const int b = bh >> 4, h = bh & 15;
    LAS unsigned char* L = F.lds;
    bf16* mix = (bf16*)(F.ws + WS_MIX);
    const int lane = F.lane, w = F.wave, r32 = lane & 31, hi = lane >> 5;
    const int tr = (w >> 1) & 1, tc = w & 1; const bool isS = w < 4;
    for (int i = F.tid; i < 2 * CMB / 4; i += NT) ((LAS unsigned*)L)[i] = 0u;
    LAS float* gpart = (LAS float*)(L + CS_GPART);
    const unsigned char* CHb = F.ws + WS_WGU + (size_t)(bh * 64) * CH_UNIT + (size_t)(F.tid >> 3) * 128 + (F.tid & 7) * 16;
    const unsigned char* VGb = F.ws + WS_SCAN + (size_t)(bh * 64) * VG_UNIT + (size_t)(F.tid >> 3) * 128 + (F.tid & 7) * 16;
    const int ldst = (F.tid >> 3) * CP + (F.tid & 7) * 16;
    const float* bonus = (const float*)(F.ws + WS_BONUS) + ((size_t)b * SEQ + 32 * tc + r32) * NH + h;
    f32x4 gng[4], gnb[4];
#pragma unroll
    for (int g = 0; g < 4; ++g) { gng[g] = *(const GAS f32x4*)(F.in[18] + h * HD + 32 * tr + 8 * g + 4 * hi); gnb[g] = *(const GAS f32x4*)(F.in[19] + h * HD + 32 * tr + 8 * g + 4 * hi); }
    v4u pre[6];
#define CS_LOAD(cc) do { _Pragma("unroll") for (int k = 0; k < 4; ++k) pre[k] = *(const GAS v4u*)(CHb + (size_t)(cc) * CH_UNIT + k * 8192); \
        pre[4] = *(const GAS v4u*)(VGb + (size_t)(cc) * VG_UNIT); pre[5] = *(const GAS v4u*)(VGb + (size_t)(cc) * VG_UNIT + 8192); } while (0)
#define CS_WRITE(buf) do { _Pragma("unroll") for (int k = 0; k < 6; ++k) *(LAS v4u*)(L + CS_DATA + (buf) * CS_DSZ + k * CMB + ldst) = pre[k]; } while (0)
    CS_LOAD(0); CS_WRITE(0); CS_LOAD(1);
    __syncthreads();
#pragma unroll 1
    for (int c = 0; c < 64; ++c) {
        const LAS unsigned char* Sc = L + (c & 1) * CMB; LAS unsigned char* Sn = L + ((c & 1) ^ 1) * CMB;
        const LAS unsigned char* D = L + CS_DATA + (c & 1) * CS_DSZ;
        if (c + 1 < 64) CS_WRITE((c + 1) & 1);
        if (c + 2 < 64) CS_LOAD(c + 2);
        const float bon = isS ? 0.f : bonus[(size_t)c * 64 * NH];
        const LAS unsigned char* Bm = D + (isS ? 0 : 1) * CMB + (32 * tc + r32) * CP + 8 * hi * 2;
        const LAS unsigned char* Cm = D + (isS ? 2 : 3) * CMB + (32 * tc + r32) * CP + (32 * tr + 4 * hi) * 2;
        f32x16 acc;
#pragma unroll
        for (int g = 0; g < 4; ++g) { const v2u ci = *(const LAS v2u*)(Cm + 16 * g); acc[4 * g] = bflo(ci.x); acc[4 * g + 1] = bfhi(ci.x); acc[4 * g + 2] = bflo(ci.y); acc[4 * g + 3] = bfhi(ci.y); }
#pragma unroll
        for (int ks = 0; ks < 4; ++ks) acc = __builtin_amdgcn_mfma_f32_32x32x16_bf16(trfrag(Sc, 16 * ks, 32 * tr, lane), *(const LAS bf16x8*)(Bm + 32 * ks), acc, 0, 0, 0);
        LAS float* gp = gpart + (c & 1) * 256;
        v2u vv[4], gg[4];
        if (isS) {
#pragma unroll
            for (int g = 0; g < 4; ++g) { v2u o; o.x = pk2(acc[4 * g], acc[4 * g + 1]); o.y = pk2(acc[4 * g + 2], acc[4 * g + 3]);
                *(LAS v2u*)(Sn + (32 * tc + r32) * CP + (32 * tr + 8 * g + 4 * hi) * 2) = o; }
        } else {
            float s1 = 0.f, s2 = 0.f;
#pragma unroll
            for (int r = 0; r < 16; ++r) { s1 += acc[r]; s2 += acc[r] * acc[r]; }
            s1 = swapsum(s1); s2 = swapsum(s2);
            if (hi == 0) { gp[(tr * 2 + tc) * 32 + r32] = s1; gp[128 + (tr * 2 + tc) * 32 + r32] = s2; }
#pragma unroll
            for (int g = 0; g < 4; ++g) { vv[g] = *(const LAS v2u*)(D + 4 * CMB + (32 * tc + r32) * CP + (32 * tr + 8 * g + 4 * hi) * 2); gg[g] = *(const LAS v2u*)(D + 5 * CMB + (32 * tc + r32) * CP + (32 * tr + 8 * g + 4 * hi) * 2); }
        }
        asm volatile("s_waitcnt lgkmcnt(0)" ::: "memory"); __builtin_amdgcn_s_barrier(); asm volatile("" ::: "memory");
        if (!isS) {
            const float t1 = gp[tc * 32 + r32] + gp[(2 + tc) * 32 + r32], t2 = gp[128 + tc * 32 + r32] + gp[128 + (2 + tc) * 32 + r32];
            const float mu = t1 * (1.f / HD); const float rstd = __builtin_amdgcn_rsqf(fmaxf(t2 * (1.f / HD) - mu * mu, 0.f) + GN_EPS);
            bf16* mp = mix + ((size_t)b * SEQ + (size_t)c * 64 + 32 * tc + r32) * DM + AW + h * HD + 32 * tr + 4 * hi;
#pragma unroll
            for (int g = 0; g < 4; ++g) {
                const float v0 = bflo(vv[g].x), v1 = bfhi(vv[g].x), v2 = bflo(vv[g].y), v3 = bfhi(vv[g].y), g0 = bflo(gg[g].x), g1 = bfhi(gg[g].x), g2 = bflo(gg[g].y), g3 = bfhi(gg[g].y);
                const float o0 = ((acc[4 * g] - mu) * rstd * gng[g][0] + gnb[g][0] + bon * v0) * g0, o1 = ((acc[4 * g + 1] - mu) * rstd * gng[g][1] + gnb[g][1] + bon * v1) * g1;
                const float o2 = ((acc[4 * g + 2] - mu) * rstd * gng[g][2] + gnb[g][2] + bon * v2) * g2, o3 = ((acc[4 * g + 3] - mu) * rstd * gng[g][3] + gnb[g][3] + bon * v3) * g3;
                v2u o; o.x = cvtpk(o0, o1); o.y = cvtpk(o2, o3); *(GAS v2u*)(mp + 8 * g) = o; }
        }
    }
    __syncthreads();
#undef CS_LOAD
#undef CS_WRITE
}
__device__ __forceinline__ void rw_finalize(Frame& F) {
    const int gw = F.bid * NWAVES + F.wave, NGW = F.G * NWAVES;
    const float* Y = (const float*)(F.ws + WS_XB); const bf16* VGb = (const bf16*)(F.ws + WS_SCAN);
    const float* bonus = (const float*)(F.ws + WS_BONUS); bf16* mix = (bf16*)(F.ws + WS_MIX);
    const float *gn_g = F.in[18], *gn_b = F.in[19];
    for (int m = gw; m < M; m += NGW) { const int b = m / SEQ, ts = m % SEQ;
        for (int h = 0; h < NH; ++h) { const int c = h * HD + F.lane; const size_t o = (size_t)m * RW + c;
            const bf16* vg = VGb + ((size_t)((b * NH + h) * 64 + (ts >> 6)) * VG_UNIT) / 2 + (ts & 63) * 64 + F.lane;
            const float y = Y[o]; const float mu = wave_sum(y) * (1.f / HD); const float d = y - mu; const float var = wave_sum(d * d) * (1.f / HD);
            const float yn = d * (1.f / sqrtf(var + GN_EPS)) * gn_g[c] + gn_b[c];
            const float val = (yn + bonus[(size_t)m * NH + h] * bf2f(vg[VG_VS / 2])) * bf2f(vg[VG_GG / 2]);
            mix[(size_t)m * DM + AW + c] = (bf16)f2bf(val); }
    }
}

constexpr int AT_K = 0, AT_V = 16384, AT_WS = 32768, AT_GATE = 34816, AT_TAB = 51200, AT_OST = 52224, AT_BYTES = AT_OST + 8 * 4096;
__device__ __forceinline__ int rel_bucket_i(int d) {
    if (d < 16) return d;
    return 16 + (d >= 19) + (d >= 21) + (d >= 24) + (d >= 27) + (d >= 31) + (d >= 35) + (d >= 40) + (d >= 46) + (d >= 52) + (d >= 59) + (d >= 67) + (d >= 77) + (d >= 87) + (d >= 99) + (d >= 113);
}

__device__ __forceinline__ void attn_unit(Frame& F, int b, int h, int qb) {
    const bf16* ub = (const bf16*)(F.ws + WS_BIG); const bf16* km = (const bf16*)(F.ws + WS_SMALL + SM_KMEAN); bf16* mix = (bf16*)(F.ws + WS_MIX);
    const float* rel_bias = F.in[8];
    LAS unsigned char* L = F.lds;
    const int lane = F.lane, wid = F.wave, r32 = lane & 31, hi = lane >> 5;
    const size_t mb = (size_t)b * SEQ;
    const int q0 = qb * 256;
    LAS float* tab = (LAS float*)(L + AT_TAB);
    LAS float* wsf = (LAS float*)(L + AT_WS) + wid * 64;
    constexpr float C2 = 0.125f * LOG2E;
    if (F.tid < 129) tab[F.tid] = rel_bias[rel_bucket_i(F.tid) * NH + h] * LOG2E;
    bf16x8 qr[4];
    { const bf16* Qw = ub + (mb + q0 + wid * 32 + r32) * INP + UQ + h * HD;
#pragma unroll
      for (int d0 = 0; d0 < 4; ++d0) qr[d0] = *(const GAS bf16x8*)(Qw + d0 * 16 + hi * 8); }
    unsigned sel = 0u;
    if (qb > 0) {
        f32x16 g = {};
        const bf16* kmp = km + ((size_t)(b * NH + h) * 16 + (r32 & 15)) * HD;
#pragma unroll
        for (int d0 = 0; d0 < 4; ++d0) { const bf16x8 kf = *(const GAS bf16x8*)(kmp + d0 * 16 + hi * 8); g = __builtin_amdgcn_mfma_f32_32x32x16_bf16(kf, qr[d0], g, 0, 0, 0); }
        LAS float* gs = (LAS float*)(L + AT_GATE) + wid * 512;
#pragma unroll
        for (int r = 0; r < 8; ++r) gs[r32 * 16 + crow(r, hi)] = g[r];
        LDS_WAIT(); asm volatile("" ::: "memory");
        float gv[16];
#pragma unroll
        for (int i = 0; i < 4; ++i) { const f32x4 t = *(const LAS f32x4*)(gs + r32 * 16 + 4 * i); gv[4 * i] = t[0]; gv[4 * i + 1] = t[1]; gv[4 * i + 2] = t[2]; gv[4 * i + 3] = t[3]; }
#pragma unroll
        for (int pass = 0; pass < 3; ++pass) { float best = -INFINITY; int bi = -1;
#pragma unroll
            for (int n = 0; n < 16; ++n) { const bool ok = (n < qb) && !((sel >> n) & 1u) && (gv[n] > best); if (ok) { best = gv[n]; bi = n; } }
            if (bi >= 0) sel |= 1u << bi; }
    }
    const bf16* ksrc = ub + (mb + lane) * INP + UK + h * HD + wid * 8;
    const bf16* vsrc = ub + (mb + 16 * (wid & 3) + (lane >> 2)) * INP + UV + h * HD + (wid >> 2) * 32 + (lane & 3) * 8;
    const int stoff = wid * 1024 + lane * 16;
    const int NTILE = 4 * (qb + 1);
    v4u kreg, vreg;
    kreg = *(const GAS v4u*)(ksrc); vreg = *(const GAS v4u*)(vsrc);
    __syncthreads();
    *(LAS v4u*)(L + AT_K + stoff) = kreg; *(LAS v4u*)(L + AT_V + stoff) = vreg;
    __syncthreads();
    float mrun = -INFINITY, lrun = 0.f; f32x16 o[2]; o[0] = f32x16{}; o[1] = f32x16{};
    const float c31 = tab[128];
    for (int jt = 0; jt < NTILE; ++jt) {
        const int cur = jt & 1;
        if (jt + 1 < NTILE) { kreg = *(const GAS v4u*)(ksrc + (size_t)(jt + 1) * 64 * INP); vreg = *(const GAS v4u*)(vsrc + (size_t)(jt + 1) * 64 * INP); }
        const int n = jt >> 2;
        const int dbase = 256 * (qb - n) + 32 * wid - 64 * (jt & 3);
        const bool lane_ok = (n == qb) || ((sel >> n) & 1u);
        const bool wave_live = (dbase + 31 >= 0) && __any(lane_ok);
        if (wave_live) {
            f32x16 p0 = {}, p1 = {};
            const LAS unsigned char* kb = L + AT_K + cur * 8192 + hi * 1024 + r32 * 16;
#pragma unroll
            for (int d0 = 0; d0 < 4; ++d0) { const bf16x8 b0 = *(const LAS bf16x8*)(kb + d0 * 2048); const bf16x8 b1 = *(const LAS bf16x8*)(kb + d0 * 2048 + 512);
                p0 = __builtin_amdgcn_mfma_f32_32x32x16_bf16(b0, qr[d0], p0, 0, 0, 0); p1 = __builtin_amdgcn_mfma_f32_32x32x16_bf16(b1, qr[d0], p1, 0, 0, 0); }
            const bool far = (dbase - 63 >= 128);
            const int dl = dbase + r32;
            if (far) {
#pragma unroll
                for (int r = 0; r < 16; ++r) { p0[r] = lane_ok ? p0[r] * C2 + c31 : -INFINITY; p1[r] = lane_ok ? p1[r] * C2 + c31 : -INFINITY; }
            } else {
#pragma unroll
                for (int r = 0; r < 16; ++r) { const int d0_ = dl - crow(r, hi), d1_ = d0_ - 32;
                    const float b0 = tab[min(max(d0_, 0), 128)], b1 = tab[min(max(d1_, 0), 128)];
                    p0[r] = (lane_ok && d0_ >= 0) ? p0[r] * C2 + b0 : -INFINITY; p1[r] = (lane_ok && d1_ >= 0) ? p1[r] * C2 + b1 : -INFINITY; }
            }
            float rm = fmaxf(p0[0], p1[0]);
#pragma unroll
            for (int r = 1; r < 16; ++r) rm = fmaxf(rm, fmaxf(p0[r], p1[r]));
            rm = swapmax(rm);
            const float mnew = fmaxf(mrun, rm);
            const float msafe = (mnew == -INFINITY) ? 0.f : mnew;
            const float alpha = __builtin_amdgcn_exp2f(mrun - msafe);
            mrun = mnew;
            float ps = 0.f;
#pragma unroll
            for (int r = 0; r < 16; ++r) { p0[r] = __builtin_amdgcn_exp2f(p0[r] - msafe); p1[r] = __builtin_amdgcn_exp2f(p1[r] - msafe); ps += p0[r] + p1[r]; }
            lrun = lrun * alpha + ps;
            if (__any(alpha != 1.f)) {
                if (hi == 0) wsf[r32] = alpha;
                LDS_WAIT(); asm volatile("" ::: "memory");
#pragma unroll
                for (int r = 0; r < 16; ++r) { const float f = wsf[crow(r, hi)]; o[0][r] *= f; o[1][r] *= f; }
                asm volatile("" ::: "memory");
            }
            v4u pw[4];
            pw[0] = (v4u){cvtpk(p0[0], p0[1]), cvtpk(p0[2], p0[3]), cvtpk(p0[4], p0[5]), cvtpk(p0[6], p0[7])};
            pw[1] = (v4u){cvtpk(p0[8], p0[9]), cvtpk(p0[10], p0[11]), cvtpk(p0[12], p0[13]), cvtpk(p0[14], p0[15])};
            pw[2] = (v4u){cvtpk(p1[0], p1[1]), cvtpk(p1[2], p1[3]), cvtpk(p1[4], p1[5]), cvtpk(p1[6], p1[7])};
            pw[3] = (v4u){cvtpk(p1[8], p1[9]), cvtpk(p1[10], p1[11]), cvtpk(p1[12], p1[13]), cvtpk(p1[14], p1[15])};
            const LAS unsigned char* vb = L + AT_V + cur * 8192 + ((lane >> 4) & 1) * 32 + (lane & 3) * 8 + (4 * hi + ((lane & 15) >> 2)) * 64;
#pragma unroll
            for (int d0 = 0; d0 < 2; ++d0)
#pragma unroll
                for (int ks = 0; ks < 4; ++ks) { const s16x4 lo = vtr(vb + d0 * 4096 + ks * 1024), hh = vtr(vb + d0 * 4096 + ks * 1024 + 512);
                    const bf16x8 vf = (bf16x8){lo[0], lo[1], lo[2], lo[3], hh[0], hh[1], hh[2], hh[3]};
                    o[d0] = __builtin_amdgcn_mfma_f32_32x32x16_bf16(__builtin_bit_cast(bf16x8, pw[ks]), vf, o[d0], 0, 0, 0); }
        }
        if (jt + 1 < NTILE) { *(LAS v4u*)(L + AT_K + (cur ^ 1) * 8192 + stoff) = kreg; *(LAS v4u*)(L + AT_V + (cur ^ 1) * 8192 + stoff) = vreg; }
        __syncthreads();
    }
    lrun = swapsum(lrun);
    if (hi == 0) wsf[32 + r32] = lrun;
    LDS_WAIT(); asm volatile("" ::: "memory");
    LAS bf16* stg = (LAS bf16*)(L + AT_OST) + wid * 2048;
#pragma unroll
    for (int r = 0; r < 16; ++r) { const int orow = crow(r, hi); const float rl = 1.f / wsf[32 + orow];
        stg[orow * 64 + r32] = (bf16)f2bf(o[0][r] * rl); stg[orow * 64 + 32 + r32] = (bf16)f2bf(o[1][r] * rl); }
    LDS_WAIT(); asm volatile("" ::: "memory");
    bf16* Ow = mix + (mb + q0 + wid * 32) * DM + h * HD;
#pragma unroll
    for (int i = 0; i < 4; ++i) { const int row = i * 8 + (lane >> 3), ch = lane & 7; const v4u v = *(const LAS v4u*)(stg + row * 64 + ch * 8); *(GAS v4u*)(Ow + (size_t)row * DM + ch * 8) = v; }
}

__device__ __forceinline__ void attn_queue(Frame& F, unsigned* head) {
    volatile LAS unsigned* slot = (volatile LAS unsigned*)(F.lds + MISC_OFF + 64);
    for (;;) {
        __syncthreads();
        if (F.tid == 0) *slot = __hip_atomic_fetch_add(head, 1u, __ATOMIC_RELAXED, __HIP_MEMORY_SCOPE_AGENT);
        __syncthreads();
        const unsigned u = *slot;
        if (u >= 512u) break;
        const int bh = (int)(u & 31u), qb = 15 - (int)(u >> 5);
        attn_unit(F, bh >> 4, bh & 15, qb);
    }
}

#ifndef REP_PHASE
#define REP_PHASE -1
#endif
#ifndef REP_EXTRA
#define REP_EXTRA 1
#endif
#ifndef MK_PER_PHASE
#define MK_PER_PHASE 0
#endif
constexpr int NPHASE = 11;
__global__ void __launch_bounds__(NT, 2) hymba_fwd(Args args) {
    extern __shared__ __attribute__((aligned(16))) unsigned char lds[];
    Frame F;
    F.lds = (LAS unsigned char*)lds;
    F.tid = threadIdx.x; F.lane = F.tid & 63; F.wave = __builtin_amdgcn_readfirstlane(F.tid >> 6);
    F.G = gridDim.x; F.bid = blockIdx.x; F.in = args.in; F.hz = args.out; F.ws = args.ws;
    volatile LAS unsigned* MISC = (volatile LAS unsigned*)(F.lds + MISC_OFF);
    for (int u = F.tid; u < (LDS_BYTES - LDSCTL_OFF) / 4; u += NT) ((LAS unsigned*)(F.lds + LDSCTL_OFF))[u] = 0u;
    __syncthreads();
    gu32* ctl = (gu32*)(F.ws + WS_CTL);
    XcdBarrier bar; bar.bar = (unsigned*)(ctl + CW_BAR); bar.x = 0; bar.st = nullptr;
    if (!MK_PER_PHASE) bar = xcd_barrier_post((unsigned*)(ctl + CW_BAR), MISC + 8);
    const int lo = args.ph_lo, hi = args.ph_hi;
#define IN(k) (lo <= (k) && (k) < hi)
#define SEAM(k) do { if (IN(k) && IN((k) + 1)) xcd_barrier(bar); } while (0)
    bf16* const Wgu = (bf16*)(F.ws + WS_WGU); bf16* const Wd = (bf16*)(F.ws + WS_WD); bf16* const Win = (bf16*)(F.ws + WS_WIN); bf16* const Wout = (bf16*)(F.ws + WS_WOUT);
    bf16* const Wgu2 = (bf16*)(F.ws + WS_F2); bf16* const Wd2 = (bf16*)(F.ws + WS_F2 + 44 * MiB);
    bf16* const Wpg = (bf16*)(F.ws + WS_WPG); bf16* const Wpu = (bf16*)(F.ws + WS_WPU);
    bf16* const XB = (bf16*)(F.ws + WS_XB); bf16* const BIG = (bf16*)(F.ws + WS_BIG); bf16* const MIX = (bf16*)(F.ws + WS_MIX); bf16* const EB = (bf16*)(F.ws + WS_SCAN); bf16* const PB = (bf16*)(F.ws + WS_PB);

    float* const stats1 = (float*)(F.ws + WS_STATS); float* const stats2 = stats1 + 2 * M; float* const stats3 = stats2 + 2 * M;
    float* const gb1 = (float*)(F.ws + WS_GB); float* const gb2 = gb1 + 2 * DM;
    float* const c1_in = (float*)(F.ws + WS_CVEC); float* const c2_in = c1_in + INP; float* const c1_gu = c2_in + INP; float* const c2_gu = c1_gu + NGU; float* const c1_pg = c2_gu + NGU; float* const c2_pg = c1_pg + DM;
    if (IN(0)) {
        int base = 0;
        ffn_weights<false>(F, 2, 3, 4, Wgu, Wd, base);
        transpose_job<true>(F, F.in[7], DM, DM, INC, Win, DM, 0, base, F.in[5], F.in[6], c1_in, c2_in);
        transpose_job<false>(F, F.in[20], DM, DM, DM, Wout, DM, 0, base);
        transpose_job<true>(F, F.in[29], DM, DM, DM, Wpg, DM, 0, base, F.in[26], F.in[27], c1_pg, c2_pg);
        transpose_job<false>(F, F.in[28], PLE, PLE, DM, Wpu, PLE, 0, base);
        transpose_job<false>(F, F.in[11], 64, 64, RW, (bf16*)(F.ws + WS_SMALL + SM_W2T), 64, 0, base);
        transpose_job<false>(F, F.in[13], 64, 64, RW, (bf16*)(F.ws + WS_SMALL + SM_A2T), 64, 0, base);
        transpose_job<false>(F, F.in[14], 160, 192, RW, (bf16*)(F.ws + WS_SMALL + SM_G2T), 192, 0, base);
        convert_bf16(F, F.in[0], XB, (size_t)M * DM);
        convert_bf16(F, F.in[1], PB, (size_t)M * PLE);
        if (F.bid == 0) for (int i = F.tid; i < DM; i += NT) { gb1[i] = F.in[5][i]; gb1[DM + i] = F.in[6][i]; gb2[i] = F.in[21][i]; gb2[DM + i] = F.in[22][i]; }
    }
    SEAM(0);
    if (IN(1)) { pg8::Gemm g{XB, Wgu, M, NGU, DM}; pg8::StaticOrder S; S.init(M, NGU, F.G, F.bid); pg8::EpiSwiGLU E{BIG, DFF};
        pg8::gemm_phase<pg8::EpiSwiGLU, pg8::StaticOrder, true, true>(F.lds, g, S, E);
        { const int nwg = (M / 256) * (NGU / 256), rem = nwg % F.G; int base = 0;
          if (rem == 0) ffn_weights<true>(F, 23, 24, 25, Wgu2, Wd2, base, F.in[21], F.in[22], c1_gu, c2_gu);
          else if (F.bid >= rem) ffn_weights<true>(F, 23, 24, 25, Wgu2, Wd2, base, F.in[21], F.in[22], c1_gu, c2_gu, (F.bid - rem) * NWAVES + F.wave, (F.G - rem) * NWAVES); } }
    SEAM(1);
    if (IN(2)) { pg8::Gemm g{BIG, Wd, M, DM, DFF}; pg8::StaticOrder S; S.init(M, DM, F.G, F.bid);
        pg8::EpiResidLN<false> E{F.in[0], F.hz, XB, DM, ALPHA, 0.5f, pg8::RowStats{nullptr, 0.f, 0.f}, nullptr, nullptr, stats1};
        pg8::gemm_phase<pg8::EpiResidLN<false>, pg8::StaticOrder, true, true>(F.lds, g, S, E); }
    SEAM(2);
    if (IN(3)) { pg8::Gemm g{XB, Win, M, INP, DM}; pg8::StaticOrder S; S.init(M, INP, F.G, F.bid); pg8::EpiBf16LN E{BIG, INP, pg8::RowStats{stats1, 1.f / DM, LN_EPS}, c1_in, c2_in};
        pg8::gemm_phase<pg8::EpiBf16LN, pg8::StaticOrder, true, true>(F.lds, g, S, E); }
    SEAM(3);
#ifndef DUP4
#define DUP4 1
#endif
    if (IN(4)) { kmean_tasks(F); __syncthreads();
#pragma unroll 1
        for (int rep_ = 0; rep_ < DUP4; ++rep_) for (int u = F.bid; u < BATCH * NH * 64; u += F.G) chunk_prepass(F, u); }
    SEAM(4);
    if (IN(5)) {
        for (int t = F.bid; t < BATCH * NH; t += F.G) chunk_scan(F, t);
        attn_queue(F, (unsigned*)(ctl + CW_QUEUE));
    }
    SEAM(5);
    if (IN(6)) { { pg8::Gemm g{MIX, Wout, M, DM, DM}; pg8::StaticOrder S; S.init(M, DM, F.G, F.bid);
          pg8::EpiResidLNip E{F.hz, XB, stats1, gb1, DM, M, ALPHA, 1.0f, 1.f / DM, LN_EPS};
          pg8::gemm_phase<pg8::EpiResidLNip, pg8::StaticOrder, true, true>(F.lds, g, S, E); }
        { pg8::Gemm g{PB, Wpu, M, DM, PLE}; pg8::StaticOrder S; S.init(M, DM, F.G, F.bid); pg8::EpiBf16<0> E{EB, DM, nullptr, 0, 0, 1.f};
          pg8::gemm_phase<pg8::EpiBf16<0>, pg8::StaticOrder, true, true>(F.lds, g, S, E); } }
    SEAM(6);
    if (IN(7)) { pg8::Gemm g{XB, Wgu2, M, NGU, DM}; pg8::StaticOrder S; S.init(M, NGU, F.G, F.bid); pg8::EpiSwiGLULN E{BIG, DFF, pg8::RowStats{stats2, 1.f / DM, LN_EPS}, c1_gu, c2_gu};
        pg8::gemm_phase<pg8::EpiSwiGLULN, pg8::StaticOrder, true, true>(F.lds, g, S, E); }
    SEAM(7);
    if (IN(8)) { pg8::Gemm g{BIG, Wd2, M, DM, DFF}; pg8::StaticOrder S; S.init(M, DM, F.G, F.bid);
        pg8::EpiResidLNip E{F.hz, XB, stats2, gb2, DM, M, ALPHA, 0.5f, 1.f / DM, LN_EPS};
        pg8::gemm_phase<pg8::EpiResidLNip, pg8::StaticOrder, true, true>(F.lds, g, S, E); }
    SEAM(8);
    if (IN(9)) { pg8::Gemm g{XB, Wpg, M, DM, DM}; pg8::StaticOrder S; S.init(M, DM, F.G, F.bid);
        pg8::EpiPleLN E{F.hz, F.hz, EB, F.in[30], DM, ALPHA, pg8::RowStats{stats3, 1.f / DM, LN_EPS}, F.in[26], F.in[27], c1_pg, c2_pg};
        pg8::gemm_phase<pg8::EpiPleLN, pg8::StaticOrder, true, true>(F.lds, g, S, E); }
    SEAM(9);
    if (IN(10)) {
        if (!MK_PER_PHASE && xb_ld((unsigned*)(ctl + CW_BAR) + XB_TMO) != 0u) {
            const float q = __builtin_nanf(""); for (size_t i = (size_t)F.bid * NT + F.tid; i < (size_t)M * DM; i += (size_t)F.G * NT) F.hz[i] = q;
        } else ln_phase<false>(F, F.hz, F.in[31], F.in[32], nullptr);
    }
#undef IN
#undef SEAM
}

extern "C" void kernel_launch(void* const* d_in, const int* in_sizes, int n_in, void* d_out, int out_size, void* d_ws, size_t ws_size, hipStream_t stream) {
    static int grid = 0;
    if (grid == 0) {
        if (n_in != 33 || out_size != M * DM || ws_size < WS_END) { fprintf(stderr, "kernel_launch: unexpected problem (n_in %d out %d ws %zu, need %zu); nothing launched\n", n_in, out_size, ws_size, (size_t)WS_END); grid = -1; return; }
        int dev = 0, cus = 0;
        if (hipGetDevice(&dev) != hipSuccess || hipDeviceGetAttribute(&cus, hipDeviceAttributeMultiprocessorCount, dev) != hipSuccess) { grid = -1; return; }
        if (hipFuncSetAttribute((const void*)hymba_fwd, hipFuncAttributeMaxDynamicSharedMemorySize, LDS_BYTES) != hipSuccess) { fprintf(stderr, "kernel_launch: hipFuncSetAttribute failed\n"); grid = -1; return; }
        grid = cus > 0 ? cus : 256;
        fprintf(stderr, "kernel_launch: grid %d, ws %zu\n", grid, ws_size);
    }
    if (grid < 0) return;
    (void)hipMemsetAsync((char*)d_ws + WS_CTL, 0, CTL_ZERO_BYTES, stream);
    Args a{};
    for (int i = 0; i < 33; ++i) a.in[i] = (const float*)d_in[i];
    a.out = (float*)d_out; a.ws = (unsigned char*)d_ws;
#if MK_PER_PHASE
    for (int p = 0; p < NPHASE; ++p) { a.ph_lo = p; a.ph_hi = p + 1; const int reps = (p == REP_PHASE) ? 1 + REP_EXTRA : 1;
        for (int r = 0; r < reps; ++r) hipLaunchKernelGGL(hymba_fwd, dim3(grid), dim3(NT), LDS_BYTES, stream, a);
        if (p == 5 && REP_PHASE >= 20) { a.ph_lo = REP_PHASE; a.ph_hi = REP_PHASE + 1; hipLaunchKernelGGL(hymba_fwd, dim3(grid), dim3(NT), LDS_BYTES, stream, a); } }
#else
    a.ph_lo = 0; a.ph_hi = NPHASE;
    hipLaunchKernelGGL(hymba_fwd, dim3(grid), dim3(NT), LDS_BYTES, stream, a);
#endif
}
```

Baseline: 1.853 ms.

## Group RWKV prepass by head-octets, lazy softmax rescale, batch epilogue loads

The RWKV chunk prepass is restructured so that each work item handles 8 heads of one chunk. The shared decay, a and gate activations are computed once per group and stay in registers or in extra LDS, and the next head's inputs are prefetched. The LDS budget grows to hold them. Attention switches to lazy online-softmax rescaling: the running max is updated only when a row's max exceeds it by a threshold, and the scale is folded into the exp for far blocks. The residual-LayerNorm epilogues batch their global loads for two row groups before computing, to overlap memory latency. The larger LDS footprint may lower occupancy, and the lazy rescale allows exp values up to 2^8 before renormalising.

```diff
diff --git a/kernel.hip b/kernel.hip
--- a/kernel.hip
+++ b/kernel.hip
@@ -141,21 +141,30 @@
 #pragma unroll
         for (int ai = 0; ai < 2; ++ai)
 #pragma unroll
-            for (int m = 0; m < 4; ++m) { const int row = u.pm * BM + ai * HALF + wr * 64 + m * 16 + fr; const size_t off = (size_t)row * ldc + col0;
+        for (int mp = 0; mp < 2; ++mp) {
+            f32x4 bs[4][2][2];
+#pragma unroll
+            for (int m = 2 * mp; m < 2 * mp + 2; ++m) { const size_t off = (size_t)(u.pm * BM + ai * HALF + wr * 64 + m * 16 + fr) * ldc + col0;
+#pragma unroll
+                for (int bj = 0; bj < 2; ++bj)
+#pragma unroll
+                    for (int n = 0; n < 2; ++n) bs[m][bj][n] = *(const f32x4*)(base + off + bj * HALF + n * 16); }
+#pragma unroll
+            for (int m = 2 * mp; m < 2 * mp + 2; ++m) { const int row = u.pm * BM + ai * HALF + wr * 64 + m * 16 + fr; const size_t off = (size_t)row * ldc + col0;
                 float mu = 0.f, rstd = 1.f; if (LNB) bst.get(row, mu, rstd);
                 float rs = 0.f, rq = 0.f;
 #pragma unroll
                 for (int bj = 0; bj < 2; ++bj)
 #pragma unroll
-                    for (int n = 0; n < 2; ++n) { f32x4 bs = *(const f32x4*)(base + off + bj * HALF + n * 16);
-                        if (LNB) bs = (bs - mu) * rstd * *(const f32x4*)(bg + col0 + bj * HALF + n * 16) + *(const f32x4*)(bb + col0 + bj * HALF + n * 16);
-                        const f32x4 o = bs * alpha + acc[ai][bj][m][n] * s;
+                    for (int n = 0; n < 2; ++n) { f32x4 b_ = bs[m][bj][n];
+                        if (LNB) b_ = (b_ - mu) * rstd * *(const f32x4*)(bg + col0 + bj * HALF + n * 16) + *(const f32x4*)(bb + col0 + bj * HALF + n * 16);
+                        const f32x4 o = b_ * alpha + acc[ai][bj][m][n] * s;
                         *(f32x4*)(out + off + bj * HALF + n * 16) = o;
                         u32x2v w; w.x = cvt_pk_bf16(o[0], o[1]); w.y = cvt_pk_bf16(o[2], o[3]); *(u32x2v*)(zb + off + bj * HALF + n * 16) = w;
                         rs += (o[0] + o[1]) + (o[2] + o[3]); rq += (o[0] * o[0] + o[1] * o[1]) + (o[2] * o[2] + o[3] * o[3]); }
                 rs += __shfl_xor(rs, 16); rq += __shfl_xor(rq, 16); rs += __shfl_xor(rs, 32); rq += __shfl_xor(rq, 32);
-                if (fq == 0) { atomicAdd(stats_out + 2 * row, rs); atomicAdd(stats_out + 2 * row + 1, rq); }
-                asm volatile("" ::: "memory"); }
+                if (fq == 0) { atomicAdd(stats_out + 2 * row, rs); atomicAdd(stats_out + 2 * row + 1, rq); } }
+            asm volatile("" ::: "memory"); }
     }
 };
 struct EpiBf16LN {
@@ -231,21 +240,30 @@
 #pragma unroll
         for (int ai = 0; ai < 2; ++ai)
 #pragma unroll
-            for (int m = 0; m < 4; ++m) { const int row = u.pm * BM + ai * HALF + wr * 64 + m * 16 + fr; const size_t off = (size_t)row * ldc + col0;
-                const float sm = st[2 * row], sq = st[2 * row + 1]; const float mu = sm * inv_n; const float rstd = __builtin_amdgcn_rsqf(fmaxf(sq * inv_n - mu * mu, 0.f) + eps);
+        for (int mp = 0; mp < 2; ++mp) {
+            f32x4 bs[4][2][2]; float sm[4], sq[4];
+#pragma unroll
+            for (int m = 2 * mp; m < 2 * mp + 2; ++m) { const int row = u.pm * BM + ai * HALF + wr * 64 + m * 16 + fr; const size_t off = (size_t)row * ldc + col0; sm[m] = st[2 * row]; sq[m] = st[2 * row + 1];
+#pragma unroll
+                for (int bj = 0; bj < 2; ++bj)
+#pragma unroll
+                    for (int n = 0; n < 2; ++n) bs[m][bj][n] = *(const f32x4*)(io + off + bj * HALF + n * 16); }
+#pragma unroll
+            for (int m = 2 * mp; m < 2 * mp + 2; ++m) { const int row = u.pm * BM + ai * HALF + wr * 64 + m * 16 + fr; const size_t off = (size_t)row * ldc + col0;
+                const float mu = sm[m] * inv_n; const float rstd = __builtin_amdgcn_rsqf(fmaxf(sq[m] * inv_n - mu * mu, 0.f) + eps);
                 float rs = 0.f, rq = 0.f;
 #pragma unroll
                 for (int bj = 0; bj < 2; ++bj)
 #pragma unroll
-                    for (int n = 0; n < 2; ++n) { const int cc = col0 + bj * HALF + n * 16; f32x4 bs = *(const f32x4*)(io + off + bj * HALF + n * 16);
-                        bs = (bs - mu) * rstd * *(const f32x4*)(gb + cc) + *(const f32x4*)(gb + ldc + cc);
-                        const f32x4 o = bs * alpha + acc[ai][bj][m][n] * s;
+                    for (int n = 0; n < 2; ++n) { const int cc = col0 + bj * HALF + n * 16;
+                        const f32x4 b_ = (bs[m][bj][n] - mu) * rstd * *(const f32x4*)(gb + cc) + *(const f32x4*)(gb + ldc + cc);
+                        const f32x4 o = b_ * alpha + acc[ai][bj][m][n] * s;
                         *(f32x4*)(io + off + bj * HALF + n * 16) = o;
                         u32x2v w; w.x = cvt_pk_bf16(o[0], o[1]); w.y = cvt_pk_bf16(o[2], o[3]); *(u32x2v*)(zb + off + bj * HALF + n * 16) = w;
                         rs += (o[0] + o[1]) + (o[2] + o[3]); rq += (o[0] * o[0] + o[1] * o[1]) + (o[2] * o[2] + o[3] * o[3]); }
                 rs += __shfl_xor(rs, 16); rq += __shfl_xor(rq, 16); rs += __shfl_xor(rs, 32); rq += __shfl_xor(rq, 32);
-                if (fq == 0) { atomicAdd(st + 2 * nrows + 2 * row, rs); atomicAdd(st + 2 * nrows + 2 * row + 1, rq); }
-                asm volatile("" ::: "memory"); }
+                if (fq == 0) { atomicAdd(st + 2 * nrows + 2 * row, rs); atomicAdd(st + 2 * nrows + 2 * row + 1, rq); } }
+            asm volatile("" ::: "memory"); }
     }
 };
 template <class Epi, class Sched, bool ALIGN_EPI = false, bool SP2 = false>
@@ -403,8 +421,8 @@
 static_assert(WS_STATS + 3 * 2 * (size_t)M * 4 <= WS_CVEC && WS_CVEC + 2 * (size_t)(INP + NGU + DM) * 4 <= CTL_ZERO_BYTES, "control region map");
 
 constexpr int RING_BYTES = 131072;
-constexpr int LDSCTL_OFF = RING_BYTES, MISC_OFF = LDSCTL_OFF + 320;
-constexpr int LDS_BYTES = 147456;
+constexpr int LDSCTL_OFF = 147456, MISC_OFF = LDSCTL_OFF + 320;
+constexpr int LDS_BYTES = 155648;
 
 #define GAS __attribute__((address_space(1)))
 #define LAS __attribute__((address_space(3)))
@@ -713,7 +731,7 @@
 constexpr int CP = 144, CMB = 64 * CP;
 enum { C_AT = 0, C_BT, C_KT, C_RT, C_BP, C_KP, C_VV, C_Q0, C_Q1, C_X0, C_X1, C_AK, C_BR, C_KR, C_NSLOT };
 static_assert(C_NSLOT * CMB <= RING_BYTES, "chunk pre-pass LDS");
-constexpr int C_SMALL = 132096;
+constexpr int C_SMALL = 148480;
 constexpr size_t CH_UNIT = 32768, CH_TT = 0, CH_PT = 8192, CH_HT = 16384, CH_YV = 24576;
 __device__ __forceinline__ bf16x8 trfrag(const LAS unsigned char* Mt, int k0, int c0, int lane) {
     const LAS unsigned char* p = Mt + (k0 + 8 * (lane >> 5) + ((lane & 15) >> 2)) * CP + (c0 + 16 * ((lane >> 4) & 1) + 4 * (lane & 3)) * 2;
@@ -742,131 +760,129 @@
     for (int g = 0; g < 4; ++g) { v2u w; w.x = pk2(v[4 * g], v[4 * g + 1]); w.y = pk2(v[4 * g + 2], v[4 * g + 3]);
         *(GAS v2u*)(G + (size_t)(c0 + r32) * 64 + r0 + 8 * g + 4 * hi) = w; }
 }
-constexpr int RAW_R = C_AT, RAW_K = C_BT, RAW_V = C_KT, RAW_E = C_RT, RAW_KK = C_BP, RAW_BB = C_KP, RAW_KP = C_VV, ACT_W = C_Q0, ACT_A = C_Q1, ACT_G = C_X0;
-constexpr int GPITCH = 400, C_PART = C_SMALL + 2048 + 256;
-static_assert(64 * GPITCH <= 3 * CMB, "gate activations fit three slots");
+constexpr int RAW_R = C_AT, RAW_K = C_BT, RAW_V = C_KT, RAW_E = C_RT, RAW_KK = C_BP, RAW_BB = C_KP, RAW_KP = C_VV, ACT_G = C_X0;
+constexpr int GPITCH = 400;
+constexpr int ACT_WP = C_NSLOT * CMB, ACT_AP = ACT_WP + CMB;
+constexpr int C_PART = C_SMALL + 2048 + 256;
+static_assert(64 * GPITCH <= 3 * CMB && ACT_AP + CMB <= LDSCTL_OFF && C_PART + 2048 <= LDS_BYTES, "RWKV group LDS map");
 constexpr size_t VG_UNIT = 16384, VG_VS = 0, VG_GG = 8192;
 #define LBAR() do { asm volatile("s_waitcnt lgkmcnt(0)" ::: "memory"); __builtin_amdgcn_s_barrier(); asm volatile("" ::: "memory"); } while (0)
-#ifndef DUP_U1
-#define DUP_U1 1
-#endif
-#ifndef DUP_U2
-#define DUP_U2 1
-#endif
-#ifndef DUP_S1
-#define DUP_S1 1
-#endif
-#ifndef DUP_S3
-#define DUP_S3 1
-#endif
-#ifndef DUP_S4
-#define DUP_S4 1
-#endif
-#ifndef DUP_S5
-#define DUP_S5 1
-#endif
-__device__ __forceinline__ void chunk_prepass(Frame& F, int unit) {
-    const int bh = unit >> 6, c = unit & 63, b = bh >> 4, h = bh & 15;
+__device__ __forceinline__ void rwkv_group(Frame& F, int grp) {
+    const int b = grp >> 7, c = (grp >> 1) & 63, hh = grp & 1;
     const size_t m0 = (size_t)b * SEQ + (size_t)c * 64;
     const bf16* ub = (const bf16*)(F.ws + WS_BIG);
     LAS unsigned char* L = F.lds;
     LAS float* totals = (LAS float*)(L + C_SMALL); LAS float* gend = totals + 512; LAS float* part = (LAS float*)(L + C_PART);
+    const int lane = F.lane, w = F.wave, r32 = lane & 31, hi = lane >> 5;
+    const float* shift_mix = F.in[9];
+    const GAS unsigned* ubase = (const GAS unsigned*)(ub + m0 * INP + UR);
+    const int prev0 = (c == 0) ? 0 : -(INP / 2);
+    const int p = F.tid & 31, t16 = F.tid >> 5;
+    unsigned gcl[10];
+    { unsigned gpl[10];
+        unsigned cl[8], pl[8];
+#pragma unroll
+        for (int n = 0; n < 8; ++n) { const int idx = F.tid + NT * n, t = idx >> 6, pp = idx & 63; const int ro = t * (INP / 2), rp = (t == 0) ? prev0 : ro - (INP / 2);
+            cl[n] = ubase[ro + 1536 + pp]; pl[n] = ubase[rp + 1536 + pp]; }
+        __builtin_amdgcn_sched_barrier(0);
+#pragma unroll
+        for (int n = 0; n < 8; ++n) { const int idx = F.tid + NT * n, t = idx >> 6, pp = idx & 63; const bool first = (c == 0 && t == 0);
+            const unsigned cu_ = cl[n], pv_ = first ? 0u : pl[n];
+            const float m0_ = shift_mix[3072 + 2 * pp], m1_ = shift_mix[3072 + 2 * pp + 1];
+            float lo = bflo(cu_) + (bflo(pv_) - bflo(cu_)) * m0_, hi_ = bfhi(cu_) + (bfhi(pv_) - bfhi(cu_)) * m1_;
+            if (pp < 32) { lo = 1.f - 2.f / (__expf(2.f * lo) + 1.f); hi_ = 1.f - 2.f / (__expf(2.f * hi_) + 1.f); *(LAS unsigned*)(L + ACT_WP + t * CP + pp * 4) = cvtpk(lo, hi_); }
+            else *(LAS unsigned*)(L + ACT_AP + t * CP + (pp - 32) * 4) = cvtpk(lo, hi_); }
+        __builtin_amdgcn_sched_barrier(0);
+#pragma unroll
+        for (int n = 0; n < 10; ++n) { const int idx = F.tid + NT * n, t = idx / 80, pp = idx - 80 * t; const int ro = t * (INP / 2), rp = (t == 0) ? prev0 : ro - (INP / 2);
+            gcl[n] = ubase[ro + 1600 + pp]; gpl[n] = ubase[rp + 1600 + pp]; }
+        __builtin_amdgcn_sched_barrier(0);
+#pragma unroll
+        for (int n = 0; n < 10; ++n) { const int idx = F.tid + NT * n, t = idx / 80, pp = idx - 80 * t; const bool first = (c == 0 && t == 0);
+            const unsigned cu_ = gcl[n], pv_ = first ? 0u : gpl[n];
+            const float m0_ = shift_mix[3200 + 2 * pp], m1_ = shift_mix[3200 + 2 * pp + 1];
+            const float lo = bflo(cu_) + (bflo(pv_) - bflo(cu_)) * m0_, hi_ = bfhi(cu_) + (bfhi(pv_) - bfhi(cu_)) * m1_;
+            gcl[n] = cvtpk(1.f / (1.f + __expf(-lo)), 1.f / (1.f + __expf(-hi_))); }
+        __builtin_amdgcn_sched_barrier(0);
+    }
+    unsigned cu[4][3], pv[4][3];
+#define RG_LOAD(hd) do { _Pragma("unroll") for (int pass = 0; pass < 4; ++pass) { const int t = t16 + 16 * pass; const int ro = t * (INP / 2), rp = (t == 0) ? prev0 : ro - (INP / 2); \
+        _Pragma("unroll") for (int a = 0; a < 3; ++a) { const int co = (a * 1024 + (hd) * HD) / 2 + p; cu[pass][a] = ubase[ro + co]; pv[pass][a] = ubase[rp + co]; } } } while (0)
+    RG_LOAD(8 * hh);
+#pragma unroll 1
+    for (int h8 = 0; h8 < 8; ++h8) {
+    const int h = 8 * hh + h8, unit = (b * NH + h) * 64 + c;
+    int tidv = F.tid; asm volatile("" : "+v"(tidv));
+    const int lane = tidv & 63, r32 = lane & 31, hi = lane >> 5, p = tidv & 31, t16 = tidv >> 5;
     bf16* CH = (bf16*)(F.ws + WS_WGU + (size_t)unit * CH_UNIT);
     bf16* VG = (bf16*)(F.ws + WS_SCAN + (size_t)unit * VG_UNIT);
-    const int lane = F.lane, w = F.wave, r32 = lane & 31, hi = lane >> 5;
-    const float* shift_mix = F.in[9];
-_Pragma("unroll 1") for (int rep_ = 0; rep_ < DUP_U1; ++rep_)
     {
-        const int p = F.tid & 31, t16 = F.tid >> 5;
-        const GAS unsigned* ubase = (const GAS unsigned*)(ub + m0 * INP + UR);
-        const int prev0 = (c == 0) ? 0 : -(INP / 2);
-        unsigned cu[4][3], pv[4][3];
-#pragma unroll
-        for (int pass = 0; pass < 4; ++pass) { const int t = t16 + 16 * pass; const int ro = t * (INP / 2), rp = (t == 0) ? prev0 : ro - (INP / 2);
-#pragma unroll
-            for (int a = 0; a < 3; ++a) { const int co = (a * 1024 + h * HD) / 2 + p; cu[pass][a] = ubase[ro + co]; pv[pass][a] = ubase[rp + co]; } }
         float mx[3][2];
 #pragma unroll
         for (int a = 0; a < 3; ++a) { mx[a][0] = shift_mix[a * 1024 + h * HD + 2 * p]; mx[a][1] = shift_mix[a * 1024 + h * HD + 2 * p + 1]; }
-#pragma unroll 1
-        for (int half = 0; half < 2; ++half) {
-            unsigned cl[9], pl[9];
-#pragma unroll
-            for (int n = 0; n < 9; ++n) { const int idx = F.tid + NT * (9 * half + n), t = idx / 144, pp = idx - 144 * t; const int ro = t * (INP / 2), rp = (t == 0) ? prev0 : ro - (INP / 2);
-                cl[n] = ubase[ro + 1536 + pp]; pl[n] = ubase[rp + 1536 + pp]; }
-            if (half == 0) {
-#pragma unroll
-                for (int pass = 0; pass < 4; ++pass) { const int t = t16 + 16 * pass; const bool first = (c == 0 && t == 0);
-#pragma unroll
-                    for (int a = 0; a < 3; ++a) { const unsigned cu_ = cu[pass][a], pv_ = first ? 0u : pv[pass][a];
-                        const float lo = bflo(cu_) + (bflo(pv_) - bflo(cu_)) * mx[a][0], hi_ = bfhi(cu_) + (bfhi(pv_) - bfhi(cu_)) * mx[a][1];
-                        *(LAS unsigned*)(L + (a == 0 ? RAW_R : a == 1 ? RAW_K : RAW_V) * CMB + t * CP + p * 4) = cvtpk(lo, hi_); } } }
-#pragma unroll
-            for (int n = 0; n < 9; ++n) { const int idx = F.tid + NT * (9 * half + n), t = idx / 144, pp = idx - 144 * t; const bool first = (c == 0 && t == 0);
-                const unsigned cu_ = cl[n], pv_ = first ? 0u : pl[n];
-                const float m0_ = shift_mix[3072 + 2 * pp], m1_ = shift_mix[3072 + 2 * pp + 1];
-                float lo = bflo(cu_) + (bflo(pv_) - bflo(cu_)) * m0_, hi_ = bfhi(cu_) + (bfhi(pv_) - bfhi(cu_)) * m1_;
-                if (pp < 32) { lo = 1.f - 2.f / (__expf(2.f * lo) + 1.f); hi_ = 1.f - 2.f / (__expf(2.f * hi_) + 1.f); *(LAS unsigned*)(L + ACT_W * CMB + t * CP + pp * 4) = cvtpk(lo, hi_); }
-                else if (pp < 64) *(LAS unsigned*)(L + ACT_A * CMB + t * CP + (pp - 32) * 4) = cvtpk(lo, hi_);
-                else { lo = 1.f / (1.f + __expf(-lo)); hi_ = 1.f / (1.f + __expf(-hi_)); *(LAS unsigned*)(L + ACT_G * CMB + t * GPITCH + (pp - 64) * 4) = cvtpk(lo, hi_); } }
-        }
-        for (int idx = F.tid; idx < 64 * 16; idx += NT) *(LAS unsigned*)(L + ACT_G * CMB + (idx >> 4) * GPITCH + (80 + (idx & 15)) * 4) = 0u;
+#pragma unroll
+        for (int pass = 0; pass < 4; ++pass) { const int t = t16 + 16 * pass; const bool first = (c == 0 && t == 0);
+#pragma unroll
+            for (int a = 0; a < 3; ++a) { const unsigned cu_ = cu[pass][a], pv_ = first ? 0u : pv[pass][a];
+                const float lo = bflo(cu_) + (bflo(pv_) - bflo(cu_)) * mx[a][0], hi_ = bfhi(cu_) + (bfhi(pv_) - bfhi(cu_)) * mx[a][1];
+                *(LAS unsigned*)(L + (a == 0 ? RAW_R : a == 1 ? RAW_K : RAW_V) * CMB + t * CP + p * 4) = cvtpk(lo, hi_); } }
+#pragma unroll
+        for (int n = 0; n < 10; ++n) { const int idx = tidv + NT * n, t = idx / 80, pp = idx - 80 * t; *(LAS unsigned*)(L + ACT_G * CMB + t * GPITCH + pp * 4) = gcl[n]; }
+        for (int idx = tidv; idx < 64 * 16; idx += NT) *(LAS unsigned*)(L + ACT_G * CMB + (idx >> 4) * GPITCH + (80 + (idx & 15)) * 4) = 0u;
+        if (h8 + 1 < 8) RG_LOAD(h + 1);
         LBAR();
     }
-_Pragma("unroll 1") for (int rep_ = 0; rep_ < DUP_U2; ++rep_)
     {
-        const int tr = (w >> 1) & 1, tc = w & 1, t = 32 * tc + r32;
+        const int tile = w & 3, half = w >> 2, tr = tile >> 1, tc = tile & 1, t = 32 * tc + r32;
         const bf16* w2t = (const bf16*)(F.ws + WS_SMALL + SM_W2T); const bf16* a2t = (const bf16*)(F.ws + WS_SMALL + SM_A2T); const bf16* g2t = (const bf16*)(F.ws + WS_SMALL + SM_G2T);
-        float a_[16], kq_[16];
-        if (w < 4) {
-            f32x16 accW = {}, accA = {};
-#pragma unroll
-            for (int ks = 0; ks < 4; ++ks) { const bf16x8 bw = *(const LAS bf16x8*)(L + ACT_W * CMB + t * CP + (16 * ks + 8 * hi) * 2), ba = *(const LAS bf16x8*)(L + ACT_A * CMB + t * CP + (16 * ks + 8 * hi) * 2);
-                const bf16x8 aw = *(const GAS bf16x8*)(w2t + (h * HD + 32 * tr + r32) * 64 + 16 * ks + 8 * hi), aa = *(const GAS bf16x8*)(a2t + (h * HD + 32 * tr + r32) * 64 + 16 * ks + 8 * hi);
-                accW = __builtin_amdgcn_mfma_f32_32x32x16_bf16(aw, bw, accW, 0, 0, 0); accA = __builtin_amdgcn_mfma_f32_32x32x16_bf16(aa, ba, accA, 0, 0, 0); }
-            const float *w0 = F.in[10], *a0 = F.in[12], *k_k = F.in[15], *k_a = F.in[16], *r_k = F.in[17];
-            float n2 = 0.f, bon = 0.f;
-#pragma unroll
-            for (int g = 0; g < 4; ++g) { const int jb = 32 * tr + 8 * g + 4 * hi;
-                const v2u rw_ = *(const LAS v2u*)(L + RAW_R * CMB + t * CP + jb * 2), kw_ = *(const LAS v2u*)(L + RAW_K * CMB + t * CP + jb * 2);
-                const float rr[4] = {bflo(rw_.x), bfhi(rw_.x), bflo(rw_.y), bfhi(rw_.y)}, kr[4] = {bflo(kw_.x), bfhi(kw_.x), bflo(kw_.y), bfhi(kw_.y)};
-                const f32x4 w0v = *(const GAS f32x4*)(w0 + h * HD + jb), a0v = *(const GAS f32x4*)(a0 + h * HD + jb), kkv = *(const GAS f32x4*)(k_k + h * HD + jb), kav = *(const GAS f32x4*)(k_a + h * HD + jb), rkv = *(const GAS f32x4*)(r_k + h * HD + jb);
-                float e4[4], kp4[4];
-#pragma unroll
-                for (int i = 0; i < 4; ++i) { const int r = 4 * g + i;
-                    const float a = 1.f / (1.f + __expf(-(a0v[i] + accA[r])));
-                    const float x = -(w0v[i] + accW[r]); const float sp = fmaxf(x, 0.f) + __logf(1.f + __expf(-fabsf(x)));
-                    e4[i] = __expf(-sp - 0.5f);
-                    const float kq = kr[i] * kkv[i]; kp4[i] = kr[i] * (1.f + (a - 1.f) * kav[i]);
-                    n2 += kq * kq; bon += rr[i] * kp4[i] * rkv[i]; a_[r] = a; kq_[r] = kq; }
-                v2u ew, kw2; ew.x = cvtpk(e4[0], e4[1]); ew.y = cvtpk(e4[2], e4[3]); kw2.x = cvtpk(kp4[0], kp4[1]); kw2.y = cvtpk(kp4[2], kp4[3]);
-                *(LAS v2u*)(L + RAW_E * CMB + t * CP + jb * 2) = ew; *(LAS v2u*)(L + RAW_KP * CMB + t * CP + jb * 2) = kw2; }
-            n2 = swapsum(n2); bon = swapsum(bon);
-            if (hi == 0) { part[tr * 64 + t] = n2; part[128 + tr * 64 + t] = bon; }
-        } else {
-            f32x16 accG = {};
-#pragma unroll
-            for (int ks = 0; ks < 12; ++ks) { const bf16x8 bg = *(const LAS bf16x8*)(L + ACT_G * CMB + t * GPITCH + (16 * ks + 8 * hi) * 2);
-                const bf16x8 ag = *(const GAS bf16x8*)(g2t + (h * HD + 32 * tr + r32) * 192 + 16 * ks + 8 * hi);
-                accG = __builtin_amdgcn_mfma_f32_32x32x16_bf16(ag, bg, accG, 0, 0, 0); }
-            tile_store_glb_t(VG + VG_GG / 2, 32 * tr, 32 * tc, accG, lane);
-        }
+        float a_[8], kq_[8];
+        f32x16 accW = {}, accA = {}, accG = {};
+#pragma unroll
+        for (int ks = 0; ks < 4; ++ks) { const bf16x8 bw = *(const LAS bf16x8*)(L + ACT_WP + t * CP + (16 * ks + 8 * hi) * 2), ba = *(const LAS bf16x8*)(L + ACT_AP + t * CP + (16 * ks + 8 * hi) * 2);
+            const bf16x8 aw = *(const GAS bf16x8*)(w2t + (h * HD + 32 * tr + r32) * 64 + 16 * ks + 8 * hi), aa = *(const GAS bf16x8*)(a2t + (h * HD + 32 * tr + r32) * 64 + 16 * ks + 8 * hi);
+            accW = __builtin_amdgcn_mfma_f32_32x32x16_bf16(aw, bw, accW, 0, 0, 0); accA = __builtin_amdgcn_mfma_f32_32x32x16_bf16(aa, ba, accA, 0, 0, 0); }
+        __builtin_amdgcn_sched_barrier(0);
+#pragma unroll 2
+        for (int ks = 0; ks < 12; ++ks) { const bf16x8 bg = *(const LAS bf16x8*)(L + ACT_G * CMB + t * GPITCH + (16 * ks + 8 * hi) * 2);
+            const bf16x8 ag = *(const GAS bf16x8*)(g2t + (h * HD + 32 * tr + r32) * 192 + 16 * ks + 8 * hi);
+            accG = __builtin_amdgcn_mfma_f32_32x32x16_bf16(ag, bg, accG, 0, 0, 0); }
+        __builtin_amdgcn_sched_barrier(0);
+        const float *w0 = F.in[10], *a0 = F.in[12], *k_k = F.in[15], *k_a = F.in[16], *r_k = F.in[17];
+        float n2 = 0.f, bon = 0.f;
+#pragma unroll
+        for (int gq = 0; gq < 2; ++gq) { const int g = 2 * half + gq, jb = 32 * tr + 8 * g + 4 * hi;
+            const v2u rw_ = *(const LAS v2u*)(L + RAW_R * CMB + t * CP + jb * 2), kw_ = *(const LAS v2u*)(L + RAW_K * CMB + t * CP + jb * 2);
+            const float rr[4] = {bflo(rw_.x), bfhi(rw_.x), bflo(rw_.y), bfhi(rw_.y)}, kr[4] = {bflo(kw_.x), bfhi(kw_.x), bflo(kw_.y), bfhi(kw_.y)};
+            const f32x4 w0v = *(const GAS f32x4*)(w0 + h * HD + jb), a0v = *(const GAS f32x4*)(a0 + h * HD + jb), kkv = *(const GAS f32x4*)(k_k + h * HD + jb), kav = *(const GAS f32x4*)(k_a + h * HD + jb), rkv = *(const GAS f32x4*)(r_k + h * HD + jb);
+            float e4[4], kp4[4], g4[4];
+#pragma unroll
+            for (int i = 0; i < 4; ++i) { const float aW = half ? accW[8 + 4 * gq + i] : accW[4 * gq + i], aA = half ? accA[8 + 4 * gq + i] : accA[4 * gq + i]; g4[i] = half ? accG[8 + 4 * gq + i] : accG[4 * gq + i];
+                const float a = 1.f / (1.f + __expf(-(a0v[i] + aA)));
+                const float x = -(w0v[i] + aW); const float sp = fmaxf(x, 0.f) + __logf(1.f + __expf(-fabsf(x)));
+                e4[i] = __expf(-sp - 0.5f);
+                const float kq = kr[i] * kkv[i]; kp4[i] = kr[i] * (1.f + (a - 1.f) * kav[i]);
+                n2 += kq * kq; bon += rr[i] * kp4[i] * rkv[i]; a_[4 * gq + i] = a; kq_[4 * gq + i] = kq; }
+            v2u ew, kw2, gw2; ew.x = cvtpk(e4[0], e4[1]); ew.y = cvtpk(e4[2], e4[3]); kw2.x = cvtpk(kp4[0], kp4[1]); kw2.y = cvtpk(kp4[2], kp4[3]); gw2.x = cvtpk(g4[0], g4[1]); gw2.y = cvtpk(g4[2], g4[3]);
+            *(LAS v2u*)(L + RAW_E * CMB + t * CP + jb * 2) = ew; *(LAS v2u*)(L + RAW_KP * CMB + t * CP + jb * 2) = kw2;
+            *(GAS v2u*)(VG + VG_GG / 2 + (size_t)t * 64 + jb) = gw2; }
+        n2 = swapsum(n2); bon = swapsum(bon);
+        if (hi == 0) { part[(tr * 2 + half) * 64 + t] = n2; part[256 + (tr * 2 + half) * 64 + t] = bon; }
         LBAR();
-        if (w < 4) {
-            const float n2t = part[t] + part[64 + t], bont = part[128 + t] + part[192 + t];
+        {
+            const float n2t = (part[t] + part[64 + t]) + (part[128 + t] + part[192 + t]), bont = (part[256 + t] + part[320 + t]) + (part[384 + t] + part[448 + t]);
             const float inv = 1.f / fmaxf(sqrtf(n2t), 1e-12f);
-            if (tr == 0 && hi == 0) ((float*)(F.ws + WS_BONUS))[(m0 + t) * NH + h] = bont;
-#pragma unroll
-            for (int g = 0; g < 4; ++g) { const int jb = 32 * tr + 8 * g + 4 * hi; float kk4[4], bb4[4];
-#pragma unroll
-                for (int i = 0; i < 4; ++i) { kk4[i] = kq_[4 * g + i] * inv; bb4[i] = kk4[i] * a_[4 * g + i]; }
+            if (tr == 0 && half == 0 && hi == 0) ((float*)(F.ws + WS_BONUS))[(m0 + t) * NH + h] = bont;
+#pragma unroll
+            for (int gq = 0; gq < 2; ++gq) { const int g = 2 * half + gq, jb = 32 * tr + 8 * g + 4 * hi; float kk4[4], bb4[4];
+#pragma unroll
+                for (int i = 0; i < 4; ++i) { kk4[i] = kq_[4 * gq + i] * inv; bb4[i] = kk4[i] * a_[4 * gq + i]; }
                 v2u kw_, bw_; kw_.x = cvtpk(kk4[0], kk4[1]); kw_.y = cvtpk(kk4[2], kk4[3]); bw_.x = cvtpk(bb4[0], bb4[1]); bw_.y = cvtpk(bb4[2], bb4[3]);
                 *(LAS v2u*)(L + RAW_KK * CMB + t * CP + jb * 2) = kw_; *(LAS v2u*)(L + RAW_BB * CMB + t * CP + jb * 2) = bw_; }
         }
         LBAR();
     }
     {
-        const int j = F.tid & 63, tg = F.tid >> 6;
+        const int j = tidv & 63, tg = tidv >> 6;
         float r_[8], e_[8], kp_[8], v_[8], kk_[8], bb_[8];
 #pragma unroll
         for (int i = 0; i < 8; ++i) { const int o = (8 * tg + i) * CP + j * 2;
@@ -896,7 +912,6 @@
             VG[VG_VS / 2 + t * 64 + j] = (bf16)f2bf(v_[i]); }
         LBAR();
     }
-_Pragma("unroll 1") for (int rep_ = 0; rep_ < DUP_S1; ++rep_)
     {
         const int p = w >> 1, tr = w & 1;
         const LAS unsigned char* A = L + ((p & 1) ? C_KT : C_BT) * CMB; const LAS unsigned char* B = L + ((p >> 1) ? C_RT : C_AT) * CMB;
@@ -925,14 +940,12 @@
             LBAR();
         }
     }
-_Pragma("unroll 1") for (int rep_ = 0; rep_ < DUP_S3; ++rep_)
     {
         const int tr = (w >> 1) & 1, tc = w & 1; f32x16 acc = {};
         if (w < 4) { acc = tile_mm<true, true>(L + C_AT * CMB, 32 * tr, L + C_X0 * CMB, 32 * tc, acc, lane); tile_store_lds(L + C_BT * CMB, 32 * tr, 32 * tc, acc, lane); }
         else { if (tr <= tc) acc = tile_mm<false, true>(L + C_AK * CMB, 32 * tr, L + C_X0 * CMB, 32 * tc, acc, lane); tile_store_lds(L + C_KT * CMB, 32 * tr, 32 * tc, acc, lane); }
         LBAR();
     }
-_Pragma("unroll 1") for (int rep_ = 0; rep_ < DUP_S4; ++rep_)
     {
         const int p = w >> 1, tr = w & 1;
         const LAS unsigned char* A = L + ((p & 1) ? C_KT : C_BT) * CMB; const LAS unsigned char* B = L + ((p >> 1) ? C_BR : C_BP) * CMB;
@@ -959,13 +972,14 @@
             } }
         LBAR();
     }
-_Pragma("unroll 1") for (int rep_ = 0; rep_ < DUP_S5; ++rep_)
     {
         const int tr = (w >> 1) & 1, tc = w & 1; f32x16 acc = {};
         acc = tile_mm<true, true>(L + C_VV * CMB, 32 * tr, L + ((w < 4) ? C_Q0 : C_Q1) * CMB, 32 * tc, acc, lane);
         tile_store_glb_t(CH + ((w < 4) ? CH_HT : CH_YV) / 2, 32 * tr, 32 * tc, acc, lane);
         LBAR();
     }
+    }
+#undef RG_LOAD
 }
 constexpr int CS_DATA = 2 * CMB, CS_DSZ = 6 * CMB, CS_GPART = CS_DATA + 2 * CS_DSZ;
 static_assert(CS_GPART + 2048 <= RING_BYTES, "chunk scan LDS");
@@ -1117,34 +1131,44 @@
                 p0 = __builtin_amdgcn_mfma_f32_32x32x16_bf16(b0, qr[d0], p0, 0, 0, 0); p1 = __builtin_amdgcn_mfma_f32_32x32x16_bf16(b1, qr[d0], p1, 0, 0, 0); }
             const bool far = (dbase - 63 >= 128);
             const int dl = dbase + r32;
+            constexpr float THR = 8.f;
+            float rm;
             if (far) {
-#pragma unroll
-                for (int r = 0; r < 16; ++r) { p0[r] = lane_ok ? p0[r] * C2 + c31 : -INFINITY; p1[r] = lane_ok ? p1[r] * C2 + c31 : -INFINITY; }
+                float a = fmaxf(p0[0], p1[0]), bq = fmaxf(p0[1], p1[1]);
+#pragma unroll
+                for (int r = 2; r < 16; r += 2) { a = fmaxf(a, fmaxf(p0[r], p1[r])); bq = fmaxf(bq, fmaxf(p0[r + 1], p1[r + 1])); }
+                rm = lane_ok ? fmaxf(a, bq) * C2 + c31 : -INFINITY;
             } else {
 #pragma unroll
                 for (int r = 0; r < 16; ++r) { const int d0_ = dl - crow(r, hi), d1_ = d0_ - 32;
                     const float b0 = tab[min(max(d0_, 0), 128)], b1 = tab[min(max(d1_, 0), 128)];
                     p0[r] = (lane_ok && d0_ >= 0) ? p0[r] * C2 + b0 : -INFINITY; p1[r] = (lane_ok && d1_ >= 0) ? p1[r] * C2 + b1 : -INFINITY; }
+                rm = fmaxf(p0[0], p1[0]);
+#pragma unroll
+                for (int r = 1; r < 16; ++r) rm = fmaxf(rm, fmaxf(p0[r], p1[r]));
             }
-            float rm = fmaxf(p0[0], p1[0]);
-#pragma unroll
-            for (int r = 1; r < 16; ++r) rm = fmaxf(rm, fmaxf(p0[r], p1[r]));
             rm = swapmax(rm);
-            const float mnew = fmaxf(mrun, rm);
-            const float msafe = (mnew == -INFINITY) ? 0.f : mnew;
-            const float alpha = __builtin_amdgcn_exp2f(mrun - msafe);
-            mrun = mnew;
-            float ps = 0.f;
-#pragma unroll
-            for (int r = 0; r < 16; ++r) { p0[r] = __builtin_amdgcn_exp2f(p0[r] - msafe); p1[r] = __builtin_amdgcn_exp2f(p1[r] - msafe); ps += p0[r] + p1[r]; }
-            lrun = lrun * alpha + ps;
-            if (__any(alpha != 1.f)) {
+            if (__any(rm > mrun + THR)) {
+                const float mnew = fmaxf(mrun, rm);
+                const float ms = (mnew == -INFINITY) ? 0.f : mnew;
+                const float alpha = __builtin_amdgcn_exp2f(mrun - ms);
+                mrun = mnew; lrun *= alpha;
                 if (hi == 0) wsf[r32] = alpha;
                 LDS_WAIT(); asm volatile("" ::: "memory");
 #pragma unroll
                 for (int r = 0; r < 16; ++r) { const float f = wsf[crow(r, hi)]; o[0][r] *= f; o[1][r] *= f; }
                 asm volatile("" ::: "memory");
             }
+            const float msafe = (mrun == -INFINITY) ? 0.f : mrun;
+            float ps = 0.f;
+            if (far) { const float ad = lane_ok ? (c31 - msafe) : -INFINITY;
+#pragma unroll
+                for (int r = 0; r < 16; ++r) { p0[r] = __builtin_amdgcn_exp2f(p0[r] * C2 + ad); p1[r] = __builtin_amdgcn_exp2f(p1[r] * C2 + ad); ps += p0[r] + p1[r]; }
+            } else {
+#pragma unroll
+                for (int r = 0; r < 16; ++r) { p0[r] = __builtin_amdgcn_exp2f(p0[r] - msafe); p1[r] = __builtin_amdgcn_exp2f(p1[r] - msafe); ps += p0[r] + p1[r]; }
+            }
+            lrun += ps;
             v4u pw[4];
             pw[0] = (v4u){cvtpk(p0[0], p0[1]), cvtpk(p0[2], p0[3]), cvtpk(p0[4], p0[5]), cvtpk(p0[6], p0[7])};
             pw[1] = (v4u){cvtpk(p0[8], p0[9]), cvtpk(p0[10], p0[11]), cvtpk(p0[12], p0[13]), cvtpk(p0[14], p0[15])};
@@ -1245,18 +1269,25 @@
         pg8::EpiResidLN<false> E{F.in[0], F.hz, XB, DM, ALPHA, 0.5f, pg8::RowStats{nullptr, 0.f, 0.f}, nullptr, nullptr, stats1};
         pg8::gemm_phase<pg8::EpiResidLN<false>, pg8::StaticOrder, true, true>(F.lds, g, S, E); }
     SEAM(2);
-    if (IN(3)) { pg8::Gemm g{XB, Win, M, INP, DM}; pg8::StaticOrder S; S.init(M, INP, F.G, F.bid); pg8::EpiBf16LN E{BIG, INP, pg8::RowStats{stats1, 1.f / DM, LN_EPS}, c1_in, c2_in};
+#ifndef DUP3
+#define DUP3 1
+#endif
+#ifndef DUP7
+#define DUP7 1
+#endif
+    if (IN(3))
+#pragma unroll 1
+    for (int rep3_ = 0; rep3_ < DUP3; ++rep3_) { pg8::Gemm g{XB, Win, M, INP, DM}; pg8::StaticOrder S; S.init(M, INP, F.G, F.bid); pg8::EpiBf16LN E{BIG, INP, pg8::RowStats{stats1, 1.f / DM, LN_EPS}, c1_in, c2_in};
         pg8::gemm_phase<pg8::EpiBf16LN, pg8::StaticOrder, true, true>(F.lds, g, S, E); }
     SEAM(3);
-#ifndef DUP4
-#define DUP4 1
-#endif
-    if (IN(4)) { kmean_tasks(F); __syncthreads();
-#pragma unroll 1
-        for (int rep_ = 0; rep_ < DUP4; ++rep_) for (int u = F.bid; u < BATCH * NH * 64; u += F.G) chunk_prepass(F, u); }
+    if (IN(4)) { kmean_tasks(F); __syncthreads(); for (int g = F.bid; g < BATCH * 64 * 2; g += F.G) rwkv_group(F, g); }
     SEAM(4);
     if (IN(5)) {
-        for (int t = F.bid; t < BATCH * NH; t += F.G) chunk_scan(F, t);
+#ifndef DUPSCAN
+#define DUPSCAN 1
+#endif
+#pragma unroll 1
+        for (int rep_ = 0; rep_ < DUPSCAN; ++rep_) for (int t = F.bid; t < BATCH * NH; t += F.G) chunk_scan(F, t);
         attn_queue(F, (unsigned*)(ctl + CW_QUEUE));
     }
     SEAM(5);
@@ -1266,7 +1297,9 @@
         { pg8::Gemm g{PB, Wpu, M, DM, PLE}; pg8::StaticOrder S; S.init(M, DM, F.G, F.bid); pg8::EpiBf16<0> E{EB, DM, nullptr, 0, 0, 1.f};
           pg8::gemm_phase<pg8::EpiBf16<0>, pg8::StaticOrder, true, true>(F.lds, g, S, E); } }
     SEAM(6);
-    if (IN(7)) { pg8::Gemm g{XB, Wgu2, M, NGU, DM}; pg8::StaticOrder S; S.init(M, NGU, F.G, F.bid); pg8::EpiSwiGLULN E{BIG, DFF, pg8::RowStats{stats2, 1.f / DM, LN_EPS}, c1_gu, c2_gu};
+    if (IN(7))
+#pragma unroll 1
+    for (int rep7_ = 0; rep7_ < DUP7; ++rep7_) { pg8::Gemm g{XB, Wgu2, M, NGU, DM}; pg8::StaticOrder S; S.init(M, NGU, F.G, F.bid); pg8::EpiSwiGLULN E{BIG, DFF, pg8::RowStats{stats2, 1.f / DM, LN_EPS}, c1_gu, c2_gu};
         pg8::gemm_phase<pg8::EpiSwiGLULN, pg8::StaticOrder, true, true>(F.lds, g, S, E); }
     SEAM(7);
     if (IN(8)) { pg8::Gemm g{BIG, Wd2, M, DM, DFF}; pg8::StaticOrder S; S.init(M, DM, F.G, F.bid);
```

New measurement: 1.836 ms. No clear change (-0.9%).
